# Kernel tuning notes

Measured on AMD Instinct MI355X. Metric: run time of the kernel, lower is better.

Reference implementation:

```python
"""One inference step of a 2-layer hybrid streaming encoder trunk (parallel gated branches).

Each layer is one sub-layer with sandwich RMSNorm and adaLN conditioning:
  shift, scale, gate = silu(c) @ W_ada + b_ada
  h   = RMSNorm_pre(x) * (1 + scale) + shift
  z   = h @ W_in   (single combined projection; columns partitioned among all branches)
  A: multi-scale trailing mean pooling minus token (4 groups, windows 2/4/8/16), per-group linear, per-channel scale
  B: spatial gating unit on 128-position chunks, u * (tril(W_s) LN(v) + b), 4 channel groups
  C: gated linear attention (GLA) with low-rank data-dependent decay, per-token causal, blocked form
  every branch output * silu(its own gate path) -> branch projection to D_MODEL
  m   = sum_i sigmoid(gm_i) * branch_i ;  out = m @ W_out
  x   = x + gate * RMSNorm_post(out)

Inputs:
  x_prompt (BATCH, SEQ, D_MODEL), x_sample (DEC_BATCH, DEC_SEQ, D_MODEL)
  state_pool (DEPTH, DEC_BATCH, POOL_HIST, D_A)      last 15 pooling-branch input rows
  state_gla  (DEPTH, DEC_BATCH, GLA_HEADS, GLA_DK, GLA_DV)  GLA recurrent state
  c_prompt (BATCH, D_MODEL), c_sample (DEC_BATCH, D_MODEL)
  weights stacked with a leading DEPTH axis.
Outputs (tuple):
  y_prompt          (BATCH, SEQ, D_MODEL)
  y_sample          (DEC_BATCH, DEC_SEQ, D_MODEL)
  new_pool_prompt   (DEPTH, BATCH, POOL_HIST, D_A)
  new_gla_prompt    (DEPTH, BATCH, GLA_HEADS, GLA_DK, GLA_DV)
  new_pool_sample   (DEPTH, DEC_BATCH, POOL_HIST, D_A)
  new_gla_sample    (DEPTH, DEC_BATCH, GLA_HEADS, GLA_DK, GLA_DV)
  new_sgu_v_sample  (DEPTH, DEC_BATCH, DEC_SEQ, D_B)   normalised v rows of the open 128-chunk
"""
import jax, jax.numpy as jnp
from jax import lax
import numpy as np

D_MODEL = 1024
BATCH = 8
SEQ = 2048
DEPTH = 2
DEC_BATCH = 8
DEC_SEQ = 64
PAST_LEN = 2048

CHUNK = 64
EPS = 1e-6
N_BRANCH = 3
POOL_WINDOWS = (2, 4, 8, 16)
POOL_GROUPS = 4
POOL_GW = D_MODEL // 8
D_A = POOL_GROUPS * POOL_GW
POOL_HIST = 16 - 1
SGU_LEN = 128
SGU_GROUPS = 4
D_B = D_MODEL // 2
SGU_GW = D_B // SGU_GROUPS
GLA_HEADS = 4
GLA_DK = D_MODEL // 2 // GLA_HEADS
GLA_DV = D_MODEL // GLA_HEADS
D_CK = GLA_HEADS * GLA_DK
D_CV = GLA_HEADS * GLA_DV
GLA_RANK = 16
GLA_NORMALIZER = 16.0
GLA_BLOCK = CHUNK // 4
SPLIT_SIZES = (D_A, D_A, D_B, D_B, D_B, D_CK, D_CK, D_CV, D_CV, GLA_RANK, N_BRANCH * D_MODEL)
D_IN = 2 * D_A + 3 * D_B + 2 * D_CK + 2 * D_CV + GLA_RANK + N_BRANCH * D_MODEL


def rmsnorm(x, g):
    xf = x.astype(jnp.float32)
    y = xf * lax.rsqrt(jnp.mean(xf * xf, axis=-1, keepdims=True) + EPS)
    return (y * g.astype(jnp.float32)).astype(x.dtype)


def layernorm(x, g):
    xf = x.astype(jnp.float32)
    mu = jnp.mean(xf, axis=-1, keepdims=True)
    xc = xf - mu
    y = xc * lax.rsqrt(jnp.mean(xc * xc, axis=-1, keepdims=True) + EPS)
    return (y * g.astype(jnp.float32)).astype(x.dtype)


def split_cols(z):
    idx = [int(i) for i in np.cumsum(SPLIT_SIZES)[:-1]]
    return jnp.split(z, idx, axis=-1)


def ada_modulation(c, w, b):
    mod = (jax.nn.silu(c) @ w + b)[:, None, :]
    shift, scale, gate = jnp.split(mod, 3, axis=-1)
    return shift, scale, gate


def pool_mixer(a, hist, pos0, pool_w, pool_scale):
    """a (B,T,D_A), hist (B,POOL_HIST,D_A) rows before a. Trailing means via cumulative sums."""
    B, T, _ = a.shape
    full = jnp.concatenate([hist, a], axis=1)
    ff = full.astype(jnp.float32)
    cs = jnp.concatenate([jnp.zeros((B, 1, D_A), jnp.float32), jnp.cumsum(ff, axis=1)], axis=1)
    end = cs[:, POOL_HIST + 1:]
    pos = pos0 + jnp.arange(T)
    means = []
    for gi, w in enumerate(POOL_WINDOWS):
        sl = slice(gi * POOL_GW, (gi + 1) * POOL_GW)
        start = cs[:, POOL_HIST + 1 - w: POOL_HIST + 1 - w + T, sl]
        cnt = jnp.minimum(w, pos + 1).astype(jnp.float32)[None, :, None]
        means.append((end[..., sl] - start) / cnt)
    d = (jnp.concatenate(means, axis=-1) - ff[:, POOL_HIST:]).astype(a.dtype)
    d = d.reshape(B, T, POOL_GROUPS, POOL_GW)
    y = jnp.einsum('btgc,gcd->btgd', d, pool_w).reshape(B, T, D_A) * pool_scale
    new_hist = full[:, -POOL_HIST:]
    return y, new_hist


def sgu_mixer(u, v, norm_g, w_s, b_s):
    """u, v (B,T,D_B); T frames start a 128-aligned chunk (T multiple of 128 or T <= 128)."""
    B, T, _ = v.shape
    L = min(T, SGU_LEN)
    nc = T // L
    vn = layernorm(v, norm_g)
    vr = vn.reshape(B, nc, L, SGU_GROUPS, SGU_GW)
    wm = jnp.tril(w_s[:, :L, :L])
    bias = b_s[:, :L].T[None, None, :, :, None]
    s = jnp.einsum('gij,bnjgc->bnigc', wm, vr) + bias
    return u * s.reshape(B, T, D_B), vn


def gla_scan(q, k, v, log_a, s0):
    """Per-token GLA: S_t = diag(a_t) S_{t-1} + k_t^T v_t, o_t = q_t S_t, swept in GLA_BLOCK blocks.
    q,k,log_a (B,T,H,DK), v (B,T,H,DV), s0 (B,H,DK,DV)."""
    B, T = q.shape[0], q.shape[1]
    pad = (-T) % GLA_BLOCK
    padt = lambda t: jnp.pad(t.astype(jnp.float32), ((0, 0), (0, pad), (0, 0), (0, 0)))

    def to_blocks(t):
        Tp, H, X = t.shape[1], t.shape[2], t.shape[3]
        return t.reshape(B, Tp // GLA_BLOCK, GLA_BLOCK, H, X).transpose(1, 0, 3, 2, 4)

    qb, kb, vb, gb = (to_blocks(padt(t)) for t in (q, k, v, log_a))
    mask = jnp.tril(jnp.ones((GLA_BLOCK, GLA_BLOCK), bool))[:, :, None]

    def step(S, inp):
        qi, ki, vi, gi = inp
        bc = jnp.cumsum(gi, axis=2)
        diff = bc[:, :, :, None, :] - bc[:, :, None, :, :]
        decay = jnp.where(mask, jnp.exp(jnp.where(mask, diff, 0.0)), 0.0)
        att = jnp.einsum('bhid,bhjd,bhijd->bhij', qi, ki, decay)
        o = jnp.einsum('bhij,bhjv->bhiv', att, vi) + jnp.einsum('bhid,bhdv->bhiv', qi * jnp.exp(bc), S)
        blast = bc[:, :, -1]
        kdec = ki * jnp.exp(blast[:, :, None, :] - bc)
        S = jnp.exp(blast)[..., None] * S + jnp.einsum('bhjd,bhjv->bhdv', kdec, vi)
        return S, o

    s_fin, ob = lax.scan(step, s0.astype(jnp.float32), (qb, kb, vb, gb))
    o = ob.transpose(1, 0, 3, 2, 4).reshape(B, T + pad, GLA_HEADS, GLA_DV)[:, :T]
    return o.astype(v.dtype), s_fin.astype(s0.dtype)


def mixer_layer(x, c, pool_hist, gla_state, pos0, lp):
    (ada_w, ada_b, pre_g, post_g, w_in, pool_w, pool_scale, sgu_g, sgu_w, sgu_b,
     wa2, ba, gla_g, w_oa, w_ob, w_oc, w_out) = lp
    B, T, _ = x.shape
    shift, scale, gate = ada_modulation(c, ada_w, ada_b)
    h = rmsnorm(x, pre_g) * (1.0 + scale) + shift
    z = h @ w_in
    a, g_a, u, v_b, g_b, q, k, v_c, g_c, z_lr, g_m = split_cols(z)
    y_a, new_hist = pool_mixer(a, pool_hist, pos0, pool_w, pool_scale)
    y_a = y_a * jax.nn.silu(g_a)
    y_b, v_rows = sgu_mixer(u, v_b, sgu_g, sgu_w, sgu_b)
    y_b = y_b * jax.nn.silu(g_b)
    log_a = jax.nn.log_sigmoid((z_lr @ wa2 + ba).astype(jnp.float32)) / GLA_NORMALIZER
    heads = lambda t, d: t.reshape(B, T, GLA_HEADS, d)
    o, new_state = gla_scan(heads(q, GLA_DK) * (GLA_DK ** -0.5), heads(k, GLA_DK),
                            heads(v_c, GLA_DV), heads(log_a, GLA_DK), gla_state)
    y_c = rmsnorm(o, gla_g).reshape(B, T, D_CV) * jax.nn.silu(g_c)
    gm = jax.nn.sigmoid(g_m)
    m = (gm[..., :D_MODEL] * (y_a @ w_oa)
         + gm[..., D_MODEL:2 * D_MODEL] * (y_b @ w_ob)
         + gm[..., 2 * D_MODEL:] * (y_c @ w_oc))
    out = m @ w_out
    x = x + gate * rmsnorm(out, post_g)
    return x, new_hist, new_state, v_rows


def setup_inputs(seed: int = 0) -> dict:
    key = jax.random.key(seed)
    ks = jax.random.split(key, 26)
    nrm = lambda k, shape, s: jax.random.normal(k, shape, jnp.float32) * s
    D = D_MODEL
    return {
        "x_prompt": nrm(ks[0], (BATCH, SEQ, D), 1.0),
        "x_sample": nrm(ks[1], (DEC_BATCH, DEC_SEQ, D), 1.0),
        "state_pool": nrm(ks[2], (DEPTH, DEC_BATCH, POOL_HIST, D_A), 1.0),
        "state_gla": nrm(ks[3], (DEPTH, DEC_BATCH, GLA_HEADS, GLA_DK, GLA_DV), 1.0),
        "c_prompt": nrm(ks[4], (BATCH, D), 1.0),
        "c_sample": nrm(ks[5], (DEC_BATCH, D), 1.0),
        "ada_w": nrm(ks[6], (DEPTH, D, 3 * D), 0.3 * D ** -0.5),
        "ada_b": nrm(ks[7], (DEPTH, 3 * D), 0.1),
        "pre_norm_g": 1.0 + nrm(ks[8], (DEPTH, D), 0.05),
        "post_norm_g": 1.0 + nrm(ks[9], (DEPTH, D), 0.05),
        "w_in": nrm(ks[10], (DEPTH, D, D_IN), D ** -0.5),
        "pool_w": nrm(ks[11], (DEPTH, POOL_GROUPS, POOL_GW, POOL_GW), POOL_GW ** -0.5),
        "pool_scale": 1.0 + nrm(ks[12], (DEPTH, D_A), 0.1),
        "sgu_norm_g": 1.0 + nrm(ks[13], (DEPTH, D_B), 0.05),
        "sgu_w": nrm(ks[14], (DEPTH, SGU_GROUPS, SGU_LEN, SGU_LEN), SGU_LEN ** -0.5),
        "sgu_b": 1.0 + nrm(ks[15], (DEPTH, SGU_GROUPS, SGU_LEN), 0.1),
        "gla_wa2": nrm(ks[16], (DEPTH, GLA_RANK, D_CK), GLA_RANK ** -0.5),
        "gla_ba": nrm(ks[17], (DEPTH, D_CK), 0.1),
        "gla_norm_g": 1.0 + nrm(ks[18], (DEPTH, GLA_DV), 0.05),
        "w_oa": nrm(ks[19], (DEPTH, D_A, D), D_A ** -0.5),
        "w_ob": nrm(ks[20], (DEPTH, D_B, D), D_B ** -0.5),
        "w_oc": nrm(ks[21], (DEPTH, D_CV, D), D_CV ** -0.5),
        "w_out": nrm(ks[22], (DEPTH, D, D), D ** -0.5),
    }


def reference(x_prompt, x_sample, state_pool, state_gla, c_prompt, c_sample,
              ada_w, ada_b, pre_norm_g, post_norm_g, w_in, pool_w, pool_scale,
              sgu_norm_g, sgu_w, sgu_b, gla_wa2, gla_ba, gla_norm_g,
              w_oa, w_ob, w_oc, w_out):
    params = (ada_w, ada_b, pre_norm_g, post_norm_g, w_in, pool_w, pool_scale,
              sgu_norm_g, sgu_w, sgu_b, gla_wa2, gla_ba, gla_norm_g,
              w_oa, w_ob, w_oc, w_out)
    xp, xs = x_prompt, x_sample
    bp = xp.shape[0]
    pool_p, gla_p, pool_s, gla_s, sgu_s = [], [], [], [], []
    for l in range(DEPTH):
        lp = tuple(p[l] for p in params)
        hist0 = jnp.zeros((bp, POOL_HIST, D_A), xp.dtype)
        s0 = jnp.zeros((bp, GLA_HEADS, GLA_DK, GLA_DV), state_gla.dtype)
        xp, hp, sp, _ = mixer_layer(xp, c_prompt, hist0, s0, 0, lp)
        xs, hs, ss, vs = mixer_layer(xs, c_sample, state_pool[l], state_gla[l], PAST_LEN, lp)
        pool_p.append(hp)
        gla_p.append(sp)
        pool_s.append(hs)
        gla_s.append(ss)
        sgu_s.append(vs)
    new_pool_prompt = jnp.stack(pool_p)
    new_gla_prompt = jnp.stack(gla_p)
    new_pool_sample = jnp.stack(pool_s)
    new_gla_sample = jnp.stack(gla_s)
    new_sgu_v_sample = jnp.stack(sgu_s)
    return (xp, xs, new_pool_prompt, new_gla_prompt, new_pool_sample, new_gla_sample, new_sgu_v_sample)
```

## Files before the change

kernel.hip:

```cpp
#include <hip/hip_runtime.h>
#include <cstdio>
#include <cstdint>

#ifndef MK_N_LAUNCHES
#define MK_N_LAUNCHES 1
#endif

namespace pg8 {
#define PG8_LAS __attribute__((address_space(3)))
typedef unsigned short bf16_t;
typedef short bf16x8 __attribute__((ext_vector_type(8)));
typedef float f32x4 __attribute__((ext_vector_type(4)));
typedef unsigned u32x4 __attribute__((ext_vector_type(4)));
constexpr int BM = 256, BK = 64, HALF = 128, HTB = HALF * BK * 2, STAGE_BYTES = 8 * HTB, NXCD = 8, WGM = 8;

__host__ __device__ __forceinline__ int lds_byte(int r, int c) { const int st = (r >> 4) * 2 + (c >> 5), rr = r & 15, cc = c & 31, ob = rr * 64 + cc * 2; return st * 1024 + (ob ^ (((ob >> 9) & 1) << 5)); }
__host__ __device__ __forceinline__ void stage_rc(int b, int& R, int& C) { const int st = b / 1024, sb = b % 1024, swz = sb ^ (((sb >> 9) & 1) << 5); R = (st >> 1) * 16 + swz / 64; C = (st & 1) * 32 + (swz % 64) / 2; }
__host__ __device__ __forceinline__ int perm32(int rho) { const int n = rho >> 4, i = rho & 15; return 8 * (i >> 2) + 4 * n + (i & 3); }

struct Unit { int pm, pn; };
struct Gemm { const bf16_t* A; const bf16_t* Bt; int lda, ldb, K; };

struct StaticOrder {
    int nM, nN, nwg, G, c;
    __host__ __device__ void init(int nM_, int nN_, int G_, int c_) { nM = nM_; nN = nN_; nwg = nM * nN; G = G_; c = c_; }
    __host__ __device__ bool next(int i, Unit& u) const {
        const long L = (long)i * G + c; if (L >= nwg) return false;
        int wgid = (int)L; { const int q = nwg / NXCD, r = nwg % NXCD, xcd = wgid % NXCD, off = wgid / NXCD; wgid = (xcd < r ? xcd * (q + 1) : r * (q + 1) + (xcd - r) * q) + off; }
        const int nig = WGM * nN, gid = wgid / nig, fm = gid * WGM, gsz = (nM - fm) < WGM ? (nM - fm) : WGM;
        u.pm = fm + ((wgid % nig) % gsz); u.pn = (wgid % nig) / gsz; return true;
    }
};

typedef float f32x2_t __attribute__((ext_vector_type(2))); typedef __bf16 bf16x2_t __attribute__((ext_vector_type(2)));
__device__ __forceinline__ unsigned cvt_pk_bf16(float lo, float hi) { f32x2_t v = {lo, hi}; bf16x2_t b = __builtin_convertvector(v, bf16x2_t); return __builtin_bit_cast(unsigned, b); }
__device__ __forceinline__ float bflo(unsigned w) { return __uint_as_float(w << 16); }
__device__ __forceinline__ float bfhi(unsigned w) { return __uint_as_float(w & 0xffff0000u); }
__device__ __forceinline__ float sigmoidf_(float x) { return __builtin_amdgcn_rcpf(1.0f + __builtin_amdgcn_exp2f(-1.4426950408889634f * x)); }

struct EpiZ {
    static constexpr bool PERM = true, AFTER_DRAIN = false, KHOOK = false;
    bf16_t* Z; int ldz; float* pool_p; float* pool_s;
    __device__ __forceinline__ void operator()(const f32x4 (&acc)[2][2][4][2], const Unit& u, int wr, int wc, int fr, int fq) const {
        const int row0 = u.pm * BM + wr * 64 + fr, col0 = u.pn * BM + wc * 32 + 8 * fq;
#pragma unroll
        for (int ai = 0; ai < 2; ++ai)
#pragma unroll
            for (int m = 0; m < 4; ++m) {
                const int r = row0 + ai * HALF + m * 16; bf16_t* rowp = Z + (size_t)r * ldz + col0;
                float* prow = nullptr;
                if (u.pn < 2) {
                    if (r < 16384) { const int t = r & 2047; if (t >= 2033) prow = pool_p + (size_t)((r >> 11) * 15 + (t - 2033)) * 512; }
                    else { const int rs = r - 16384, t = rs & 63; if (t >= 49) prow = pool_s + (size_t)((rs >> 6) * 15 + (t - 49)) * 512; }
                }
#pragma unroll
                for (int bj = 0; bj < 2; ++bj) {
                    const f32x4 v0 = acc[ai][bj][m][0], v1 = acc[ai][bj][m][1];
                    u32x4 w; w.x = cvt_pk_bf16(v0[0], v0[1]); w.y = cvt_pk_bf16(v0[2], v0[3]); w.z = cvt_pk_bf16(v1[0], v1[1]); w.w = cvt_pk_bf16(v1[2], v1[3]);
                    *(u32x4*)(rowp + bj * HALF) = w;
                    if (prow) { *(f32x4*)(prow + col0 + bj * HALF) = v0; *(f32x4*)(prow + col0 + bj * HALF + 4) = v1; }
                }
            }
    }
};
struct EpiGm {
    static constexpr bool PERM = true, AFTER_DRAIN = false, KHOOK = false;
    bf16_t* Z; int ldz;
    __device__ __forceinline__ void operator()(const f32x4 (&acc)[2][2][4][2], const Unit& u, int wr, int wc, int fr, int fq) const {
        const int row0 = u.pm * BM + wr * 64 + fr, col0 = u.pn * BM + wc * 32 + 8 * fq;
#pragma unroll
        for (int ai = 0; ai < 2; ++ai)
#pragma unroll
            for (int m = 0; m < 4; ++m) {
                bf16_t* rowp = Z + (size_t)(row0 + ai * HALF + m * 16) * ldz + col0;
#pragma unroll
                for (int bj = 0; bj < 2; ++bj) {
                    const f32x4 v0 = acc[ai][bj][m][0], v1 = acc[ai][bj][m][1];
                    u32x4 w; w.x = cvt_pk_bf16(sigmoidf_(v0[0]), sigmoidf_(v0[1])); w.y = cvt_pk_bf16(sigmoidf_(v0[2]), sigmoidf_(v0[3]));
                    w.z = cvt_pk_bf16(sigmoidf_(v1[0]), sigmoidf_(v1[1])); w.w = cvt_pk_bf16(sigmoidf_(v1[2]), sigmoidf_(v1[3]));
                    *(u32x4*)(rowp + bj * HALF) = w;
                }
            }
    }
};
struct EpiMerge {
    static constexpr bool PERM = true, AFTER_DRAIN = false, KHOOK = true;
    const bf16_t* G; int ldg; bf16_t* Mo; int ldm;
    __device__ __forceinline__ void khook(f32x4 (&acc)[2][2][4][2], const Unit& u, int t, int wr, int wc, int fr, int fq) const {
        if (t != 8 && t != 16) return;
        const int br = (t == 8) ? 0 : 1;
        asm volatile("" : "+v"(fr), "+v"(fq));
        const int row0 = u.pm * BM + wr * 64 + fr, col0 = u.pn * BM + wc * 32 + 8 * fq;
#pragma unroll
        for (int ai = 0; ai < 2; ++ai)
#pragma unroll
            for (int m = 0; m < 4; ++m) {
                const bf16_t* gp = G + (size_t)(row0 + ai * HALF + m * 16) * ldg + br * 1024 + col0;
#pragma unroll
                for (int bj = 0; bj < 2; ++bj) {
                    const u32x4 nu = *(const u32x4*)(gp + bj * HALF), de = *(const u32x4*)(gp + 1024 + bj * HALF);
                    f32x4 r0, r1;
                    r0[0] = bflo(nu.x) * __builtin_amdgcn_rcpf(bflo(de.x)); r0[1] = bfhi(nu.x) * __builtin_amdgcn_rcpf(bfhi(de.x));
                    r0[2] = bflo(nu.y) * __builtin_amdgcn_rcpf(bflo(de.y)); r0[3] = bfhi(nu.y) * __builtin_amdgcn_rcpf(bfhi(de.y));
                    r1[0] = bflo(nu.z) * __builtin_amdgcn_rcpf(bflo(de.z)); r1[1] = bfhi(nu.z) * __builtin_amdgcn_rcpf(bfhi(de.z));
                    r1[2] = bflo(nu.w) * __builtin_amdgcn_rcpf(bflo(de.w)); r1[3] = bfhi(nu.w) * __builtin_amdgcn_rcpf(bfhi(de.w));
                    acc[ai][bj][m][0] *= r0; acc[ai][bj][m][1] *= r1;
                }
                asm volatile("" ::: "memory");
            }
    }
    __device__ __forceinline__ void operator()(const f32x4 (&acc)[2][2][4][2], const Unit& u, int wr, int wc, int fr, int fq) const {
        const int row0 = u.pm * BM + wr * 64 + fr, col0 = u.pn * BM + wc * 32 + 8 * fq;
#pragma unroll
        for (int ai = 0; ai < 2; ++ai)
#pragma unroll
            for (int m = 0; m < 4; ++m) {
                const int r = row0 + ai * HALF + m * 16;
                const bf16_t* gp = G + (size_t)r * ldg + 2048 + col0; bf16_t* rowp = Mo + (size_t)r * ldm + col0;
#pragma unroll
                for (int bj = 0; bj < 2; ++bj) {
                    const u32x4 g = *(const u32x4*)(gp + bj * HALF);
                    const f32x4 v0 = acc[ai][bj][m][0], v1 = acc[ai][bj][m][1];
                    u32x4 w; w.x = cvt_pk_bf16(v0[0] * bflo(g.x), v0[1] * bfhi(g.x)); w.y = cvt_pk_bf16(v0[2] * bflo(g.y), v0[3] * bfhi(g.y));
                    w.z = cvt_pk_bf16(v1[0] * bflo(g.z), v1[1] * bfhi(g.z)); w.w = cvt_pk_bf16(v1[2] * bflo(g.w), v1[3] * bfhi(g.w));
                    *(u32x4*)(rowp + bj * HALF) = w;
                }
            }
    }
};
struct EpiF32 {
    static constexpr bool PERM = false, AFTER_DRAIN = false, KHOOK = false;
    float* C; int ldc;
    __device__ __forceinline__ void operator()(const f32x4 (&acc)[2][2][4][2], const Unit& u, int wr, int wc, int fr, int fq) const {
        const int row0 = u.pm * BM + wr * 64 + fr, col0 = u.pn * BM + wc * 32 + 4 * fq;
#pragma unroll
        for (int ai = 0; ai < 2; ++ai)
#pragma unroll
            for (int m = 0; m < 4; ++m) { float* rowp = C + (size_t)(row0 + ai * HALF + m * 16) * ldc + col0;
#pragma unroll
                for (int bj = 0; bj < 2; ++bj)
#pragma unroll
                    for (int n = 0; n < 2; ++n) *(f32x4*)(rowp + bj * HALF + n * 16) = acc[ai][bj][m][n]; }
    }
};

template <class Epi, class Sched, bool ALIGN_EPI>
__device__ __forceinline__ void gemm_phase(PG8_LAS unsigned char* lds, const Gemm g, const Sched& S, const Epi& E) {
    int tid_ = threadIdx.x; asm volatile("" : "+v"(tid_));
    const int tid = tid_, wid = __builtin_amdgcn_readfirstlane(tid >> 6), lane = tid & 63, wr = wid >> 2, wc = wid & 3, fr = lane & 15, fq = lane >> 4;
    const int K = g.K, nt = K / BK;
    unsigned voffA[2], voffB[2];
#pragma unroll
    for (int i = 0; i < 2; ++i) { int R, C; stage_rc(tid * 16 + i * 8192, R, C); const int Rb = Epi::PERM ? ((R & ~31) + perm32(R & 31)) : R;
        voffA[i] = (unsigned)(R * g.lda + C) * 2u; voffB[i] = (unsigned)(Rb * g.ldb + C) * 2u; }
    const size_t kstep = (size_t)(BK * 2);
    const size_t hstepA = (size_t)HALF * g.lda * 2, hstepB = (size_t)HALF * g.ldb * 2;
    const size_t tstepA = 2 * hstepA, tstepB = 2 * hstepB;
    const unsigned ldsw = (unsigned)wid * 1024u;
    const int aoff = lds_byte(wr * 64 + fr, fq * 8), boff = lds_byte(wc * 32 + fr, fq * 8);
#define PG8_SA(b, h) (((b) * 2 + (h)) * HTB)
#define PG8_SB(b, h) ((4 + (b) * 2 + (h)) * HTB)
#define PG8_STAGE(bufoff, gbase, voff) do { _Pragma("unroll") for (int _i = 0; _i < 2; ++_i) \
        __builtin_amdgcn_global_load_lds((const unsigned*)((const char*)(gbase) + (voff)[_i]), (PG8_LAS unsigned*)(lds + (bufoff) + ldsw + _i * 8192), 16, 0, 0); } while (0)
#define PG8_LDA(dst, b, h) do { _Pragma("unroll") for (int m = 0; m < 4; ++m) _Pragma("unroll") for (int k = 0; k < 2; ++k) dst[m][k] = *(const PG8_LAS bf16x8*)(lds + PG8_SA(b, h) + aoff + m * 2048 + k * 1024); } while (0)
#define PG8_LDB(dst, b, h) do { _Pragma("unroll") for (int n = 0; n < 2; ++n) _Pragma("unroll") for (int k = 0; k < 2; ++k) dst[n][k] = *(const PG8_LAS bf16x8*)(lds + PG8_SB(b, h) + boff + n * 2048 + k * 1024); } while (0)
#define PG8_MMA(ai, bj, At, Bt) do { __builtin_amdgcn_s_setprio(1); _Pragma("unroll") for (int m = 0; m < 4; ++m) _Pragma("unroll") for (int n = 0; n < 2; ++n) _Pragma("unroll") for (int k = 0; k < 2; ++k) \
        acc[ai][bj][m][n] = __builtin_amdgcn_mfma_f32_16x16x32_bf16(Bt[n][k], At[m][k], acc[ai][bj][m][n], 0, 0, 0); __builtin_amdgcn_s_setprio(0); } while (0)
#define PG8_WAIT_V(n) asm volatile("s_waitcnt vmcnt(" #n ")" ::: "memory")
#define PG8_WAIT_L(n) asm volatile("s_waitcnt lgkmcnt(" #n ")" ::: "memory")
#define PG8_BAR __builtin_amdgcn_s_barrier()
#define PG8_SCHED __builtin_amdgcn_sched_barrier(0)
    Unit cur, nxt; int ui = 0;
    if (!S.next(0, cur)) return;
    f32x4 acc[2][2][4][2];
#pragma unroll
    for (int a = 0; a < 2; ++a)
#pragma unroll
        for (int b = 0; b < 2; ++b)
#pragma unroll
            for (int m = 0; m < 4; ++m)
#pragma unroll
                for (int n = 0; n < 2; ++n) acc[a][b][m][n] = (f32x4){0.f, 0.f, 0.f, 0.f};
    bf16x8 At[4][2], B0[2][2], B1[2][2];
    const char* cA = (const char*)g.A + (size_t)cur.pm * tstepA; const char* cB = (const char*)g.Bt + (size_t)cur.pn * tstepB;
    PG8_STAGE(PG8_SB(0, 0), cB, voffB); PG8_STAGE(PG8_SB(0, 1), cB + hstepB, voffB); PG8_STAGE(PG8_SA(0, 0), cA, voffA); PG8_STAGE(PG8_SA(0, 1), cA + hstepA, voffA);
    if (wr == 1) PG8_BAR;
    PG8_WAIT_V(2); PG8_BAR;
    PG8_STAGE(PG8_SB(1, 0), cB + kstep, voffB); PG8_STAGE(PG8_SA(1, 0), cA + kstep, voffA); PG8_STAGE(PG8_SB(1, 1), cB + hstepB + kstep, voffB);
    PG8_WAIT_V(6); PG8_BAR;
    for (;;) {
        const bool has_next = S.next(ui + 1, nxt);
        const char* nA = has_next ? (const char*)g.A + (size_t)nxt.pm * tstepA : cA; const char* nB = has_next ? (const char*)g.Bt + (size_t)nxt.pn * tstepB : cB;
        for (int t = 0; t < nt; t += 2) {
            const bool last = (t == nt - 2);
            const char* a1 = cA + (size_t)(t + 1) * kstep;
            const char* a2 = last ? nA : cA + (size_t)(t + 2) * kstep; const char* b2 = last ? nB : cB + (size_t)(t + 2) * kstep;
            const char* a3 = a2 + kstep; const char* b3 = b2 + kstep;
            if constexpr (Epi::KHOOK) E.khook(acc, cur, t, wr, wc, fr, fq);
            PG8_LDB(B0, 0, 0); PG8_LDB(B1, 0, 1); PG8_SCHED; PG8_LDA(At, 0, 0); PG8_STAGE(PG8_SA(1, 1), a1 + hstepA, voffA);
            PG8_WAIT_V(8); PG8_WAIT_L(0); PG8_BAR; PG8_MMA(0, 0, At, B0); PG8_MMA(0, 1, At, B1); PG8_BAR; PG8_SCHED;
            PG8_LDA(At, 0, 1); PG8_STAGE(PG8_SB(0, 0), b2, voffB); PG8_STAGE(PG8_SB(0, 1), b2 + hstepB, voffB); PG8_STAGE(PG8_SA(0, 0), a2, voffA);
            PG8_WAIT_V(8); PG8_WAIT_L(0); PG8_BAR; PG8_MMA(1, 0, At, B0); PG8_MMA(1, 1, At, B1); PG8_BAR; PG8_SCHED;
            PG8_LDB(B0, 1, 0); PG8_LDB(B1, 1, 1); PG8_SCHED; PG8_LDA(At, 1, 0); PG8_STAGE(PG8_SA(0, 1), a2 + hstepA, voffA);
            PG8_WAIT_V(8); PG8_WAIT_L(0); PG8_BAR; PG8_MMA(0, 0, At, B0); PG8_MMA(0, 1, At, B1); PG8_BAR; PG8_SCHED;
            PG8_LDA(At, 1, 1); PG8_STAGE(PG8_SB(1, 0), b3, voffB); PG8_STAGE(PG8_SB(1, 1), b3 + hstepB, voffB); PG8_STAGE(PG8_SA(1, 0), a3, voffA);
            PG8_WAIT_V(8); PG8_WAIT_L(0); PG8_BAR; PG8_MMA(1, 0, At, B0); PG8_MMA(1, 1, At, B1); PG8_BAR; PG8_SCHED;
        }
        if constexpr (ALIGN_EPI) { if (wr == 0) PG8_BAR; }
        E(acc, cur, wr, wc, fr, fq);
        if (!has_next) break;
#pragma unroll
        for (int a = 0; a < 2; ++a)
#pragma unroll
            for (int b = 0; b < 2; ++b)
#pragma unroll
                for (int m = 0; m < 4; ++m)
#pragma unroll
                    for (int n = 0; n < 2; ++n) acc[a][b][m][n] = (f32x4){0.f, 0.f, 0.f, 0.f};
        cur = nxt; cA = nA; cB = nB; ++ui;
        if constexpr (ALIGN_EPI) { if (wr == 1) PG8_BAR; }
    }
    PG8_WAIT_V(0);
    if constexpr (!ALIGN_EPI) { if (wr == 0) PG8_BAR; }
    PG8_BAR;
#undef PG8_SA
#undef PG8_SB
#undef PG8_STAGE
#undef PG8_LDA
#undef PG8_LDB
#undef PG8_MMA
#undef PG8_WAIT_V
#undef PG8_WAIT_L
#undef PG8_BAR
#undef PG8_SCHED
}
}

constexpr int NWAVES = 8;
constexpr int DM = 1024, MP = 16384, MS = 512, MT = MP + MS;
constexpr int SEQ = 2048, DSEQ = 64, DEPTH = 2, NB = 8;
constexpr int D_IN = 8720;
constexpr int ZP = 5632;
constexpr int CA = 0, CU = 512, CVB = 1024, CQ = 1536, CK = 2048, CGC = 2560, CGA = 3584, CGB = 4096, CVC = 4608, CY = 3584;
constexpr int N1A = 5632, N1B = 3072, N1 = N1A + N1B;
constexpr float EPS = 1e-6f;
constexpr size_t O_YP = 0, O_YS = 16777216, O_PP = 17301504, O_GP = 17424384, O_PS = 19521536, O_GS = 19644416, O_SV = 21741568, O_END = 22265856;

constexpr size_t MiB = 1u << 20;
constexpr size_t WS_CTL = 0, CTL_ZERO_BYTES = 64 * 1024;
constexpr size_t WS_MOD = 1 * MiB;
constexpr size_t WS_SGUW = 1 * MiB + 512 * 1024;
constexpr size_t WS_PWT = 1 * MiB + 768 * 1024;
constexpr size_t WS_ZLR = 2 * MiB;
constexpr size_t WS_WLR = 3 * MiB + 512 * 1024;
constexpr size_t WS_WLRB = 3 * MiB + 640 * 1024;
constexpr size_t WS_W1 = 4 * MiB;
constexpr size_t WS_WCAT = 38 * MiB;
constexpr size_t WS_WOUT = 46 * MiB;
constexpr size_t WS_XN = 50 * MiB;
constexpr size_t WS_Z = 83 * MiB;
constexpr size_t WS_ABUF = WS_Z + (size_t)MT * ZP * 2;
constexpr size_t WS_DEC = WS_ABUF + (size_t)1056 * 5120;
constexpr size_t WS_END = WS_DEC + (size_t)1056 * 512;
static_assert(WS_ZLR + (size_t)MT * 16 * 4 <= WS_WLR && WS_W1 + (size_t)2 * N1 * 1024 * 2 <= WS_WCAT && WS_WCAT + (size_t)2 * 1024 * 2048 * 2 <= WS_WOUT && WS_WOUT + (size_t)2 * 1024 * 1024 * 2 <= WS_XN && WS_XN + (size_t)MT * 1024 * 2 <= WS_Z, "ws map");
constexpr int CW_TMO = 0, CW_BAR = 4096;

constexpr int RING_BYTES = 131072, LDSCTL_OFF = RING_BYTES, MISC_OFF = LDSCTL_OFF + 320, LDS_BYTES = 147456;

#define GAS __attribute__((address_space(1)))
#define LAS __attribute__((address_space(3)))
typedef unsigned short bf16;
typedef unsigned v4u __attribute__((ext_vector_type(4)));
typedef unsigned v2u __attribute__((ext_vector_type(2)));
typedef float f32x4 __attribute__((ext_vector_type(4)));
typedef GAS unsigned gu32;
#define RLX_AGENT __ATOMIC_RELAXED, __HIP_MEMORY_SCOPE_AGENT
#define LDS_WAIT() asm volatile("s_waitcnt lgkmcnt(0)" ::: "memory")
__device__ __forceinline__ unsigned f2bf(float f) { unsigned u = __builtin_bit_cast(unsigned, f); return (u + 0x7fffu + ((u >> 16) & 1u)) >> 16; }
__device__ __forceinline__ unsigned pk2(float lo, float hi) { return f2bf(lo) | (f2bf(hi) << 16); }
__device__ __forceinline__ float bf2f(bf16 v) { return __uint_as_float((unsigned)v << 16); }
__device__ __forceinline__ float siluf_(float x) { return x * __builtin_amdgcn_rcpf(1.0f + __expf(-x)); }

#define XB_TMO      128
#define XB_XCNT(j)  (256  + 64 * (j))
#define XB_XSUB(j)  (1280 + 64 * (j))
#define XB_XGEN(j)  (2304 + 64 * (j))
#define XB_TOP      3328
#define XB_TOPGEN   3392
#define XCD_BAR_WORDS 3456
#define XB_SPIN_CAP (1u << 18)
__device__ __forceinline__ unsigned xb_ld(unsigned* p)              { return __hip_atomic_load(p, __ATOMIC_RELAXED, __HIP_MEMORY_SCOPE_AGENT); }
__device__ __forceinline__ unsigned xb_add(unsigned* p, unsigned v) { return __hip_atomic_fetch_add(p, v, __ATOMIC_RELAXED, __HIP_MEMORY_SCOPE_AGENT); }
__device__ __forceinline__ unsigned xb_xcc_id() { return (unsigned)__builtin_amdgcn_s_getreg((3 << 11) | 20) & 0xFu; }
#define XB_SPIN(cond, bar) do { unsigned _sp = 0; while (cond) { __builtin_amdgcn_s_sleep(1); \
    if ((++_sp & 255u) == 0u) { if (xb_ld(&(bar)[XB_TMO])) break; if (_sp > XB_SPIN_CAP) { atomicAdd(&(bar)[XB_TMO], 1u); break; } } } } while (0)
struct XcdBarrier { unsigned* bar; unsigned x; volatile LAS unsigned* st; };
__device__ __forceinline__ XcdBarrier xcd_barrier_post(unsigned* bar, volatile LAS unsigned* st) {
    XcdBarrier b; b.bar = bar; b.x = xb_xcc_id(); b.st = st;
    if (threadIdx.x == 0) (void)xb_add(&bar[XB_XCNT(b.x)], 1u);
    return b;
}
__device__ __forceinline__ void xcd_barrier_complete(unsigned* bar, unsigned x, unsigned& nloc, unsigned& nx) {
    const unsigned G = gridDim.x * gridDim.y * gridDim.z;
    unsigned sum, cnt, mine, sp = 0u;
    for (;;) {
        sum = 0u; cnt = 0u; mine = 0u;
#pragma unroll
        for (unsigned j = 0; j < 16; ++j) { const unsigned c = xb_ld(&bar[XB_XCNT(j)]); sum += c; cnt += (c > 0u) ? 1u : 0u; mine = (j == x) ? c : mine; }
        if (sum == G) break;
        __builtin_amdgcn_s_sleep(1);
        if ((++sp & 255u) == 0u) { if (xb_ld(&bar[XB_TMO])) break; if (sp > XB_SPIN_CAP) { atomicAdd(&bar[XB_TMO], 1u); break; } }
    }
    nloc = mine > 0u ? mine : 1u; nx = cnt > 0u ? cnt : 1u;
}
__device__ __forceinline__ void xcd_barrier(const XcdBarrier& b) {
    asm volatile("s_waitcnt vmcnt(0)" ::: "memory");
    __syncthreads();
    if (threadIdx.x == 0) {
        unsigned* bar = b.bar;
        __builtin_amdgcn_s_waitcnt(0);
        unsigned nloc = b.st[0], nx = b.st[1];
        if (nloc == 0u) { xcd_barrier_complete(bar, b.x, nloc, nx); b.st[0] = nloc; b.st[1] = nx; }
        const unsigned old = xb_add(&bar[XB_XSUB(b.x)], 1u);
        const unsigned gen = old / nloc;
        if (old + 1u == (gen + 1u) * nloc) {
            __builtin_amdgcn_fence(__ATOMIC_RELEASE, "agent");
            asm volatile("s_waitcnt vmcnt(0)" ::: "memory");
            const unsigned og = xb_add(&bar[XB_TOP], 1u);
            const unsigned tg = og / nx;
            if (og + 1u == (tg + 1u) * nx) xb_add(&bar[XB_TOPGEN], 1u);
            else XB_SPIN(xb_ld(&bar[XB_TOPGEN]) == tg, bar);
            __builtin_amdgcn_fence(__ATOMIC_ACQUIRE, "agent");
            xb_add(&bar[XB_XGEN(b.x)], 1u);
            asm volatile("s_waitcnt vmcnt(0)" ::: "memory");
        } else {
            XB_SPIN(xb_ld(&bar[XB_XGEN(b.x)]) == gen, bar);
            __builtin_amdgcn_fence(__ATOMIC_ACQUIRE, "agent");
            asm volatile("s_waitcnt vmcnt(0)" ::: "memory");
        }
    }
    __syncthreads();
}

__device__ __forceinline__ int opq(int x) { asm volatile("" : "+v"(x)); return x; }
struct Frame {
    LAS unsigned char* lds;
    int tid, lane, wave, vcu, G;
};
__device__ __forceinline__ float wave_sum(float v) {
    v += __int_as_float(__builtin_amdgcn_ds_swizzle(__float_as_int(v), 0x041F));
    v += __int_as_float(__builtin_amdgcn_ds_swizzle(__float_as_int(v), 0x081F));
    v += __int_as_float(__builtin_amdgcn_ds_swizzle(__float_as_int(v), 0x101F));
    v += __int_as_float(__builtin_amdgcn_ds_swizzle(__float_as_int(v), 0x201F));
    v += __int_as_float(__builtin_amdgcn_ds_swizzle(__float_as_int(v), 0x401F));
    const auto rr = __builtin_amdgcn_permlane32_swap(__float_as_uint(v), __float_as_uint(v), false, false);
    return __uint_as_float(rr[0]) + __uint_as_float(rr[1]);
}
enum { I_XP = 0, I_XS, I_SPOOL, I_SGLA, I_CP, I_CS, I_ADAW, I_ADAB, I_PREG, I_POSTG, I_WIN, I_POOLW, I_POOLS, I_SGUG, I_SGUW, I_SGUB, I_WA2, I_BA, I_GLAG, I_WOA, I_WOB, I_WOC, I_WOUT, N_IN };
struct Args { const float* in[N_IN]; float* out; unsigned char* ws; int ph_lo, ph_hi, li, pad; };

__device__ __forceinline__ void transpose_item(const float* src, int ldsrc, bf16* dst, int ldd, LAS float* scr, int lane) {
#pragma unroll 8
    for (int i = 0; i < 32; ++i) { const int kk = 2 * i + (lane >> 5); scr[kk * 33 + (lane & 31)] = src[(size_t)kk * ldsrc + (lane & 31)]; }
    LDS_WAIT(); asm volatile("" ::: "memory");
    const int c = lane & 7;
#pragma unroll
    for (int j = 0; j < 4; ++j) { const int n = (lane >> 3) + 8 * j; const LAS float* s = scr + (8 * c) * 33 + n;
        v4u o; o.x = pk2(s[0 * 33], s[1 * 33]); o.y = pk2(s[2 * 33], s[3 * 33]); o.z = pk2(s[4 * 33], s[5 * 33]); o.w = pk2(s[6 * 33], s[7 * 33]);
        *(GAS v4u*)(dst + (size_t)n * ldd + 8 * c) = o; }
    LDS_WAIT(); asm volatile("" ::: "memory");
}
__device__ __forceinline__ int w1_src_col(int n) {
    if (n < 512) return n;
    if (n < 1024) return 1024 + (n - 512);
    if (n < 1536) return 1536 + (n - 1024);
    if (n < 2048) return 2560 + (n - 1536);
    if (n < 2560) return 3072 + (n - 2048);
    if (n < 3584) return 4608 + (n - 2560);
    if (n < 4096) return 512 + (n - 3584);
    if (n < 4608) return 2048 + (n - 4096);
    if (n < 5632) return 3584 + (n - 4608);
    return 5648 + (n - 5632);
}
__device__ __forceinline__ int batch_of_row(int m) { return m < MP ? (m >> 11) : 8 + ((m - MP) >> 6); }

__device__ __forceinline__ void xn_row(const float* xrow, const float* g, const float* mod  , bf16* orow, int lane) {
    const GAS f32x4* xr = (const GAS f32x4*)xrow + lane;
    f32x4 v[4]; float s = 0.f;
#pragma unroll
    for (int j = 0; j < 4; ++j) { v[j] = xr[64 * j]; s += (v[j].x * v[j].x + v[j].y * v[j].y) + (v[j].z * v[j].z + v[j].w * v[j].w); }
    const float rstd = 1.0f / sqrtf(wave_sum(s) * (1.f / DM) + EPS);
    GAS unsigned long long* o8 = (GAS unsigned long long*)orow + lane;
#pragma unroll
    for (int j = 0; j < 4; ++j) {
        const int c = 4 * lane + 256 * j;
        const f32x4 gg = *(const f32x4*)(g + c), sh = *(const f32x4*)(mod + c), sc = *(const f32x4*)(mod + 1024 + c);
        const f32x4 h = (v[j] * rstd) * gg * (sc + 1.0f) + sh;
        o8[64 * j] = (unsigned long long)pk2(h.x, h.y) | ((unsigned long long)pk2(h.z, h.w) << 32);
    }
}

constexpr int NPH = 18;

__global__ void __launch_bounds__(NWAVES * 64, 2) mk_fwd(Args args) {
    extern __shared__ __attribute__((aligned(16))) unsigned char lds[];
    Frame F;
    F.lds = (LAS unsigned char*)lds;
    volatile LAS unsigned* MISC = (volatile LAS unsigned*)(F.lds + MISC_OFF);
    F.tid = threadIdx.x; F.lane = F.tid & 63; F.wave = __builtin_amdgcn_readfirstlane(F.tid >> 6);
    F.G = gridDim.x; { const int bx = blockIdx.x; F.vcu = (F.G % 8 == 0) ? (bx % 8) * (F.G / 8) + bx / 8 : bx; }
    unsigned char* ws = args.ws;
    gu32* ctl = (gu32*)(ws + WS_CTL);
    for (int u = F.tid; u < (LDS_BYTES - LDSCTL_OFF) / 4; u += NWAVES * 64) ((LAS unsigned*)(F.lds + LDSCTL_OFF))[u] = 0u;
    __syncthreads();
    XcdBarrier bar; bar.bar = (unsigned*)(ctl + CW_BAR); bar.x = 0; bar.st = nullptr;
    if (MK_N_LAUNCHES == 1) bar = xcd_barrier_post((unsigned*)(ctl + CW_BAR), MISC + 8);
#define GRID_BAR() do { if (MK_N_LAUNCHES == 1) xcd_barrier(bar); } while (0)
    const int lo = args.ph_lo, hi = args.ph_hi;
#ifndef ABLMASK
#define ABLMASK 0xffff
#endif
#define IN(k) (lo <= (k) && (k) < hi)
#define PHASE_BEGIN() do { F.tid = opq((int)threadIdx.x); F.lane = F.tid & 63; } while (0)
#define KON(b) ((ABLMASK >> (b)) & 1)
    float* mod_all = (float*)(ws + WS_MOD);
    float* zlr = (float*)(ws + WS_ZLR);
    float* wlr_all = (float*)(ws + WS_WLR);
    bf16* XN = (bf16*)(ws + WS_XN);
    bf16* Z = (bf16*)(ws + WS_Z);
    float* OUTF = (float*)(ws + WS_Z);
    float* dout = args.out;
    const int gw = F.vcu * NWAVES + F.wave, NGW = F.G * NWAVES;

    if (KON(0) && IN(0)) {
        PHASE_BEGIN();
        LAS float* scr = (LAS float*)(F.lds + F.wave * 16384);
        constexpr int I_W1 = (1024 / 64) * (N1 / 32);
        constexpr int I_OA = (512 / 64) * 32, I_OC = (1024 / 64) * 32, I_OUT = (1024 / 64) * 32;
        constexpr int PER_L = I_W1 + 2 * I_OA + I_OC + I_OUT;
        for (int it = gw; it < 2 * PER_L; it += NGW) {
            const int l = it / PER_L; int r = it % PER_L;
            if (r < I_W1) { const int nb = r % (N1 / 32), kb = r / (N1 / 32); const int n0 = 32 * nb, k0 = 64 * kb;
                transpose_item(args.in[I_WIN] + (size_t)l * 1024 * D_IN + (size_t)k0 * D_IN + w1_src_col(n0), D_IN, (bf16*)(ws + WS_W1) + ((size_t)l * N1 + n0) * 1024 + k0, 1024, scr, F.lane); continue; }
            r -= I_W1;
            bf16* wcat = (bf16*)(ws + WS_WCAT) + (size_t)l * 1024 * 2048;
            if (r < I_OA) { const int nb = r % 32, kb = r / 32; transpose_item(args.in[I_WOA] + (size_t)l * 512 * 1024 + (size_t)(64 * kb) * 1024 + 32 * nb, 1024, wcat + (size_t)(32 * nb) * 2048 + 64 * kb, 2048, scr, F.lane); continue; }
            r -= I_OA;
            if (r < I_OA) { const int nb = r % 32, kb = r / 32; transpose_item(args.in[I_WOB] + (size_t)l * 512 * 1024 + (size_t)(64 * kb) * 1024 + 32 * nb, 1024, wcat + (size_t)(32 * nb) * 2048 + 512 + 64 * kb, 2048, scr, F.lane); continue; }
            r -= I_OA;
            if (r < I_OC) { const int nb = r % 32, kb = r / 32; transpose_item(args.in[I_WOC] + (size_t)l * 1024 * 1024 + (size_t)(64 * kb) * 1024 + 32 * nb, 1024, wcat + (size_t)(32 * nb) * 2048 + 1024 + 64 * kb, 2048, scr, F.lane); continue; }
            r -= I_OC;
            { const int nb = r % 32, kb = r / 32; transpose_item(args.in[I_WOUT] + (size_t)l * 1024 * 1024 + (size_t)(64 * kb) * 1024 + 32 * nb, 1024, (bf16*)(ws + WS_WOUT) + (size_t)l * 1024 * 1024 + (size_t)(32 * nb) * 1024 + 64 * kb, 1024, scr, F.lane); }
        }
        for (int i = blockIdx.x * 512 + F.tid; i < 2 * 4 * 128 * 128; i += F.G * 512) {
            const int jj = i & 127, ii = (i >> 7) & 127, lg = i >> 14;
            ((bf16*)(ws + WS_SGUW))[i] = (bf16)f2bf(jj <= ii ? args.in[I_SGUW][i] : 0.f);
            ((bf16*)(ws + WS_PWT))[i] = (bf16)f2bf(args.in[I_POOLW][(size_t)lg * 16384 + jj * 128 + ii]);
        }
        for (int i = blockIdx.x * 512 + F.tid; i < 2 * 16 * 1024; i += F.G * 512) { const int l = i >> 14, r = (i >> 10) & 15, k = i & 1023; ((bf16*)(ws + WS_WLRB))[i] = (bf16)f2bf(args.in[I_WIN][(size_t)l * 1024 * D_IN + (size_t)k * D_IN + 5632 + r]); }
        for (int i = blockIdx.x * 512 + F.tid; i < 2 * 16 * 1024; i += F.G * 512) { const int l = i >> 14, r = (i >> 10) & 15, k = i & 1023; wlr_all[i] = args.in[I_WIN][(size_t)l * 1024 * D_IN + (size_t)k * D_IN + 5632 + r]; }
        __syncthreads();
        LAS float* sc = (LAS float*)F.lds;
        LAS float* part = (LAS float*)(F.lds + 65536);
        for (int it = F.vcu; it < 2 * 48; it += F.G) {
            const int l = it / 48, j0 = (it % 48) * 64;
            for (int i = F.tid; i < 16 * 1024; i += 512) { const int bi = i >> 10, k = i & 1023; const float cv = bi < 8 ? args.in[I_CP][bi * 1024 + k] : args.in[I_CS][(bi - 8) * 1024 + k]; sc[i] = siluf_(cv); }
            __syncthreads();
            float a[16];
#pragma unroll
            for (int b = 0; b < 16; ++b) a[b] = 0.f;
            const float* wp = args.in[I_ADAW] + (size_t)l * 1024 * 3072 + j0 + F.lane;
            for (int k = F.wave * 128; k < F.wave * 128 + 128; ++k) {
                const float w = wp[(size_t)k * 3072];
#pragma unroll
                for (int b = 0; b < 16; ++b) a[b] += sc[b * 1024 + k] * w;
            }
#pragma unroll
            for (int b = 0; b < 16; ++b) part[(F.wave * 16 + b) * 64 + F.lane] = a[b];
            __syncthreads();
            for (int i = F.tid; i < 16 * 64; i += 512) { const int b = i >> 6, j = i & 63; float s = 0.f;
#pragma unroll
                for (int w = 0; w < 8; ++w) s += part[(w * 16 + b) * 64 + j];
                mod_all[((size_t)l * 16 + b) * 3072 + j0 + j] = s + args.in[I_ADAB][l * 3072 + j0 + j]; }
            __syncthreads();
        }
        GRID_BAR();
    }
    if (KON(1) && IN(1)) {
        PHASE_BEGIN();
        for (int m = gw; m < MT; m += NGW) {
            const float* xrow = m < MP ? args.in[I_XP] + (size_t)m * DM : args.in[I_XS] + (size_t)(m - MP) * DM;
            xn_row(xrow, args.in[I_PREG], mod_all + (size_t)batch_of_row(m) * 3072, XN + (size_t)m * DM, F.lane);
        }
        GRID_BAR();
    }
    for (int l = 0; l < DEPTH; ++l) {
        const int pb = 2 + 8 * l;
        const float* mod_l = mod_all + (size_t)l * 16 * 3072;
        const bf16* W1 = (const bf16*)(ws + WS_W1) + (size_t)l * N1 * 1024;
        if (KON(2) && IN(pb + 0)) {
        PHASE_BEGIN();
            {
                const bf16* wl = (const bf16*)(ws + WS_WLRB) + (size_t)l * 16 * 1024;
                const int fr = F.lane & 15, fq = F.lane >> 4;
                for (int tile = gw; tile < MT / 16; tile += NGW) {
                    const bf16* ap = XN + (size_t)(16 * tile + fr) * DM + 8 * fq; const bf16* bp = wl + (size_t)fr * 1024 + 8 * fq;
                    pg8::f32x4 acc = {0.f, 0.f, 0.f, 0.f};
#pragma unroll 8
                    for (int s = 0; s < 32; ++s) {
                        const pg8::bf16x8 af = *(const GAS pg8::bf16x8*)(ap + 32 * s), bf = *(const GAS pg8::bf16x8*)(bp + 32 * s);
                        acc = __builtin_amdgcn_mfma_f32_16x16x32_bf16(af, bf, acc, 0, 0, 0);
                    }
#pragma unroll
                    for (int e = 0; e < 4; ++e) zlr[(size_t)(16 * tile + 4 * fq + e) * 16 + fr] = acc[e];
                }
            }
            __syncthreads();
            pg8::Gemm g{XN, W1, 1024, 1024, 1024}; pg8::StaticOrder S; S.init(MT / 256, N1A / 256, F.G, (int)blockIdx.x);
            pg8::EpiZ E{Z, ZP, dout + O_PP + (size_t)l * NB * 15 * 512, dout + O_PS + (size_t)l * NB * 15 * 512};
            pg8::gemm_phase<pg8::EpiZ, pg8::StaticOrder, true>(F.lds, g, S, E);
            GRID_BAR();
        }
        if (KON(3) && IN(pb + 1)) {
        PHASE_BEGIN();
            {
                LAS float* at = (LAS float*)F.lds;
                LAS unsigned char* DT = F.lds + 79 * 128 * 4;
                const int fr = F.lane & 15, fq = F.lane >> 4;
                for (int it = F.vcu; it < (MT / 64) * 4; it += F.G) {
                    const int tile = it >> 2, g = it & 3, w = 2 << g;
                    const int m0 = tile * 64; const bool smp = m0 >= MP;
                    const int bb = smp ? ((m0 - MP) >> 6) : (m0 >> 11), t0 = smp ? 0 : (m0 & 2047), pos0 = smp ? SEQ : 0;
                    for (int i = F.tid; i < 79 * 16; i += 512) {
                        const int ri = i >> 4, p = i & 15, t = t0 - 15 + ri; f32x4 v0 = {0.f, 0.f, 0.f, 0.f}, v1 = v0;
                        if (t >= 0) { const v4u raw = *(const GAS v4u*)(Z + (size_t)(m0 - 15 + ri) * ZP + CA + g * 128 + 8 * p);
                            v0 = (f32x4){pg8::bflo(raw.x), pg8::bfhi(raw.x), pg8::bflo(raw.y), pg8::bfhi(raw.y)}; v1 = (f32x4){pg8::bflo(raw.z), pg8::bfhi(raw.z), pg8::bflo(raw.w), pg8::bfhi(raw.w)}; }
                        else if (smp) { const float* sp = args.in[I_SPOOL] + (((size_t)l * NB + bb) * 15 + (15 + t)) * 512 + g * 128 + 8 * p; v0 = *(const f32x4*)sp; v1 = *(const f32x4*)(sp + 4); }
                        *(LAS f32x4*)(at + ri * 128 + 8 * p) = v0; *(LAS f32x4*)(at + ri * 128 + 8 * p + 4) = v1;
                    }
                    __syncthreads();
                    {
                        const int tt = F.tid >> 3, c0 = 16 * (F.tid & 7);
                        const int pos = pos0 + t0 + tt; const float rc = 1.0f / (float)((pos + 1) < w ? (pos + 1) : w);
                        f32x4 s[4];
#pragma unroll
                        for (int q = 0; q < 4; ++q) s[q] = (f32x4){0.f, 0.f, 0.f, 0.f};
                        for (int k = 0; k < w; ++k) {
#pragma unroll
                            for (int q = 0; q < 4; ++q) s[q] += *(const LAS f32x4*)(at + (tt + 15 - k) * 128 + c0 + 4 * q);
                        }
                        unsigned pk[8];
#pragma unroll
                        for (int q = 0; q < 4; ++q) { const f32x4 a0 = *(const LAS f32x4*)(at + (tt + 15) * 128 + c0 + 4 * q); const f32x4 dd = s[q] * rc - a0; pk[2 * q] = pk2(dd.x, dd.y); pk[2 * q + 1] = pk2(dd.z, dd.w); }
                        *(LAS v4u*)(DT + tt * 272 + c0 * 2) = (v4u){pk[0], pk[1], pk[2], pk[3]}; *(LAS v4u*)(DT + tt * 272 + c0 * 2 + 16) = (v4u){pk[4], pk[5], pk[6], pk[7]};
                    }
                    __syncthreads();
                    {
                        const int ctw = F.wave;
                        const bf16* pwt = (const bf16*)(ws + WS_PWT) + ((size_t)(l * 4 + g) * 128 + 16 * ctw + fr) * 128 + 8 * fq;
                        pg8::bf16x8 pwf[4];
#pragma unroll
                        for (int s2 = 0; s2 < 4; ++s2) pwf[s2] = *(const GAS pg8::bf16x8*)(pwt + 32 * s2);
                        const f32x4 ps = *(const f32x4*)(args.in[I_POOLS] + l * 512 + g * 128 + 16 * ctw + 4 * fq);
#pragma unroll
                        for (int rt = 0; rt < 4; ++rt) {
                            pg8::f32x4 acc = {0.f, 0.f, 0.f, 0.f};
#pragma unroll
                            for (int s2 = 0; s2 < 4; ++s2) { const pg8::bf16x8 df = *(const LAS pg8::bf16x8*)(DT + (16 * rt + fr) * 272 + (32 * s2 + 8 * fq) * 2); acc = __builtin_amdgcn_mfma_f32_16x16x32_bf16(pwf[s2], df, acc, 0, 0, 0); }
                            bf16* p = Z + (size_t)(m0 + 16 * rt + fr) * ZP + CGA + g * 128 + 16 * ctw + 4 * fq;
                            const v2u graw = *(const GAS v2u*)p;
                            v2u o; o.x = pk2(acc[0] * ps.x * siluf_(pg8::bflo(graw.x)), acc[1] * ps.y * siluf_(pg8::bfhi(graw.x))); o.y = pk2(acc[2] * ps.z * siluf_(pg8::bflo(graw.y)), acc[3] * ps.w * siluf_(pg8::bfhi(graw.y)));
                            *(GAS v2u*)p = o;
                        }
                    }
                    __syncthreads();
                }
            }
            {
                LAS unsigned char* VN = F.lds;
                LAS unsigned char* WT = F.lds + 128 * 272;
                const int fr = F.lane & 15, fq = F.lane >> 4;
                for (int it = F.vcu; it < 136 * 4; it += F.G) {
                    const int ch = it >> 2, g = it & 3;
                    const bool smp = ch >= 128; const int L = smp ? 64 : 128, m0 = smp ? MP + (ch - 128) * 64 : ch * 128;
                    for (int i = F.tid; i < 2048; i += 512) { const int row = i >> 4, p = i & 15;
                        *(LAS v4u*)(WT + row * 272 + p * 16) = *(const GAS v4u*)((const bf16*)(ws + WS_SGUW) + ((size_t)(l * 4 + g) * 128 + row) * 128 + 8 * p); }
                    for (int j = F.wave; j < L; j += 8) {
                        const v4u raw = *(const GAS v4u*)(Z + (size_t)(m0 + j) * ZP + CVB + 8 * F.lane);
                        float x[8]; x[0] = pg8::bflo(raw.x); x[1] = pg8::bfhi(raw.x); x[2] = pg8::bflo(raw.y); x[3] = pg8::bfhi(raw.y); x[4] = pg8::bflo(raw.z); x[5] = pg8::bfhi(raw.z); x[6] = pg8::bflo(raw.w); x[7] = pg8::bfhi(raw.w);
                        float s = 0.f;
#pragma unroll
                        for (int e = 0; e < 8; ++e) s += x[e];
                        const float mu = wave_sum(s) * (1.f / 512.f); float q = 0.f;
#pragma unroll
                        for (int e = 0; e < 8; ++e) { x[e] -= mu; q += x[e] * x[e]; }
                        const float rstd = 1.0f / sqrtf(wave_sum(q) * (1.f / 512.f) + EPS);
                        if ((F.lane >> 4) == g) {
                            const int c0 = 8 * (F.lane & 15);
                            const f32x4 g0 = *(const f32x4*)(args.in[I_SGUG] + l * 512 + g * 128 + c0), g1 = *(const f32x4*)(args.in[I_SGUG] + l * 512 + g * 128 + c0 + 4);
                            const f32x4 y0 = (f32x4){x[0], x[1], x[2], x[3]} * rstd * g0, y1 = (f32x4){x[4], x[5], x[6], x[7]} * rstd * g1;
                            *(LAS v4u*)(VN + j * 272 + c0 * 2) = (v4u){pk2(y0.x, y0.y), pk2(y0.z, y0.w), pk2(y1.x, y1.y), pk2(y1.z, y1.w)};
                            if (smp) { float* dp = dout + O_SV + (((size_t)l * NB + (ch - 128)) * 64 + j) * 512 + g * 128 + c0; *(f32x4*)dp = y0; *(f32x4*)(dp + 4) = y1; }
                        }
                    }
                    __syncthreads();
                    {
                        const int ctw = F.wave;
                        pg8::bf16x8 vfr[4];
#pragma unroll
                        for (int s2 = 0; s2 < 4; ++s2) {
                            if (32 * s2 < L) {
                                typedef short v4i16_t __attribute__((ext_vector_type(4)));
                                const int q_ = fr >> 2, p_ = F.lane & 3;
                                const v4i16_t lo = __builtin_amdgcn_ds_read_tr16_b64_v4i16((LAS v4i16_t*)(VN + (32 * s2 + 8 * fq + q_) * 272 + (16 * ctw + 4 * p_) * 2));
                                const v4i16_t hi = __builtin_amdgcn_ds_read_tr16_b64_v4i16((LAS v4i16_t*)(VN + (32 * s2 + 8 * fq + 4 + q_) * 272 + (16 * ctw + 4 * p_) * 2));
                                vfr[s2] = (pg8::bf16x8){lo[0], lo[1], lo[2], lo[3], hi[0], hi[1], hi[2], hi[3]};
                            } else vfr[s2] = (pg8::bf16x8){0, 0, 0, 0, 0, 0, 0, 0};
                        }
#pragma unroll
                        for (int rt = 0; rt < 8; ++rt) {
                            if (16 * rt < L) {
                                pg8::f32x4 acc = {0.f, 0.f, 0.f, 0.f};
#pragma unroll
                                for (int s2 = 0; s2 < 4; ++s2) if (s2 <= (rt >> 1)) { const pg8::bf16x8 wf = *(const LAS pg8::bf16x8*)(WT + (16 * rt + fr) * 272 + (32 * s2 + 8 * fq) * 2); acc = __builtin_amdgcn_mfma_f32_16x16x32_bf16(vfr[s2], wf, acc, 0, 0, 0); }
                                const int i = 16 * rt + fr; const float bias = args.in[I_SGUB][(l * 4 + g) * 128 + i];
                                const size_t rb = (size_t)(m0 + i) * ZP + g * 128 + 16 * ctw + 4 * fq;
                                const v2u uraw = *(const GAS v2u*)(Z + rb + CU), graw = *(const GAS v2u*)(Z + rb + CGB);
                                v2u o; o.x = pk2(pg8::bflo(uraw.x) * (acc[0] + bias) * siluf_(pg8::bflo(graw.x)), pg8::bfhi(uraw.x) * (acc[1] + bias) * siluf_(pg8::bfhi(graw.x)));
                                o.y = pk2(pg8::bflo(uraw.y) * (acc[2] + bias) * siluf_(pg8::bflo(graw.y)), pg8::bfhi(uraw.y) * (acc[3] + bias) * siluf_(pg8::bfhi(graw.y)));
                                *(GAS v2u*)(Z + rb + CGB) = o;
                            }
                        }
                    }
                    __syncthreads();
                }
            }
            {
                constexpr int PQ = 272;
                LAS unsigned char* QT = F.lds;
                LAS unsigned char* KT = F.lds + 64 * PQ;
                LAS float* tot = (LAS float*)(F.lds + 2 * 64 * PQ);
                const int d = F.tid & 127, tg = __builtin_amdgcn_readfirstlane(F.tid >> 7);
                for (int it = F.vcu; it < 1056; it += F.G) {
                    const bool smp = it >= 1024; const int bh = smp ? it - 1024 : it >> 5, c = smp ? 0 : it & 31, bb = bh >> 2, h = bh & 3;
                    const int mb = (smp ? MP + bb * 64 : bb * SEQ) + c * 64;
                    float w2[16];
#pragma unroll
                    for (int r = 0; r < 16; ++r) w2[r] = args.in[I_WA2][(size_t)l * 16 * 512 + r * 512 + h * 128 + d];
                    const float bad = args.in[I_BA][l * 512 + h * 128 + d];
                    float bl[16], qv[16], kv[16]; float run = 0.f;
#pragma unroll
                    for (int i = 0; i < 16; ++i) {
                        const size_t m = (size_t)(mb + 16 * tg + i);
                        const float* zr = zlr + m * 16; float x = bad;
#pragma unroll
                        for (int r = 0; r < 16; ++r) x += zr[r] * w2[r];
                        const float ls = fminf(x, 0.f) - log1pf(__expf(-fabsf(x)));
                        run += ls * (1.0f / 16.0f); bl[i] = run;
                        qv[i] = bf2f(Z[m * ZP + CQ + h * 128 + d]); kv[i] = bf2f(Z[m * ZP + CK + h * 128 + d]);
                    }
                    tot[tg * 128 + d] = run;
                    asm volatile("s_waitcnt vmcnt(0)" ::: "memory");
                    __syncthreads();
                    float off = 0.f, total = 0.f;
#pragma unroll
                    for (int g2 = 0; g2 < 4; ++g2) { const float tv = tot[g2 * 128 + d]; total += tv; if (g2 < tg) off += tv; }
                    unsigned kp[8];
#pragma unroll
                    for (int i = 0; i < 16; ++i) {
                        const float b = off + bl[i]; const float eb = __expf(b);
                        const unsigned qb = f2bf(qv[i] * 0.08838834764831845f * eb), kb = f2bf(kv[i] * __expf(-b));
                        const int t = 16 * tg + i;
                        *(LAS bf16*)(QT + t * PQ + d * 2) = (bf16)qb; *(LAS bf16*)(KT + t * PQ + d * 2) = (bf16)kb;
                        Z[(size_t)(mb + t) * ZP + CQ + h * 128 + d] = (bf16)qb;
                        if (i & 1) kp[i >> 1] |= kb << 16; else kp[i >> 1] = kb;
                    }
                    {
                        bf16* kd = Z + (size_t)(mb + (d >> 1)) * ZP + CK + h * 128 + (d & 1) * 64 + 16 * tg;
                        *(v4u*)kd = (v4u){kp[0], kp[1], kp[2], kp[3]}; *(v4u*)(kd + 8) = (v4u){kp[4], kp[5], kp[6], kp[7]};
                    }
                    float* decg = (float*)(ws + WS_DEC) + (size_t)it * 128;
                    if (tg == 0) decg[d] = __expf(total);
                    __syncthreads();
                    {
                        const int lane = F.lane, rt = F.wave & 3, fr = lane & 15, fq = lane >> 4;
                        bf16* ab = (bf16*)(ws + WS_ABUF) + (size_t)it * 2560;
#pragma unroll
                        for (int cc = 0; cc < 2; ++cc) {
                            const int ct = 2 * (F.wave >> 2) + cc;
                            if (ct <= rt) {
                                pg8::f32x4 acc = {0.f, 0.f, 0.f, 0.f};
#pragma unroll
                                for (int s = 0; s < 4; ++s) {
                                    const pg8::bf16x8 kf = *(const LAS pg8::bf16x8*)(KT + (16 * ct + fr) * PQ + (32 * s + 8 * fq) * 2);
                                    const pg8::bf16x8 qf = *(const LAS pg8::bf16x8*)(QT + (16 * rt + fr) * PQ + (32 * s + 8 * fq) * 2);
                                    acc = __builtin_amdgcn_mfma_f32_16x16x32_bf16(kf, qf, acc, 0, 0, 0);
                                }
                                const int t = 16 * rt + fr, j0 = 16 * ct + 4 * fq;
                                v2u w;
                                w.x = pk2(j0 + 0 <= t ? acc[0] : 0.f, j0 + 1 <= t ? acc[1] : 0.f); w.y = pk2(j0 + 2 <= t ? acc[2] : 0.f, j0 + 3 <= t ? acc[3] : 0.f);
                                *(v2u*)(ab + (rt * (rt + 1) / 2 + ct) * 256 + fr * 16 + 4 * fq) = w;
                            }
                        }
                    }
                    __syncthreads();
                }
            }
            GRID_BAR();
        }
        if (KON(9) && IN(pb + 2)) {
        PHASE_BEGIN();
            constexpr int SB_A = 0, SB_Q = 9216, SB_KT = 26624, SB_V = 45056, SB_DEC = 50176, SB_SZ = 50688, SB_ST = 2 * SB_SZ, ST_SZ = 8704;
            constexpr int PA = 144, PQ2 = 272, PK = 144, PV = 80, PS = 272;
            const int tid = F.tid, lane = F.lane, fr = lane & 15, fq = lane >> 4;
            const int ct = F.wave & 1, rto = F.wave >> 1;
            for (int u = tid; u < 2 * SB_SZ / 16; u += 512) *(LAS v4u*)(F.lds + u * 16) = (v4u){0u, 0u, 0u, 0u};
            __syncthreads();
            for (int it = F.vcu; it < 512; it += F.G) {
                const bool smp = it >= 256; const int id = it & 255, bh = id >> 3, sl = id & 7, bb = bh >> 2, h = bh & 3;
                const int nch = smp ? 1 : 32, m0 = smp ? MP + bb * 64 : bb * SEQ, item0 = smp ? 1024 + bh : bh * 32;
                const int dvc = h * 256 + 32 * sl;
                pg8::f32x4 accS[2];
                float* sout = dout + (smp ? O_GS : O_GP) + (((size_t)l * NB + bb) * 4 + h) * 128 * 256 + 32 * sl + 16 * ct + fr;
                if (smp) {
                    const float* s0 = args.in[I_SGLA] + (((size_t)l * NB + bb) * 4 + h) * 128 * 256 + 32 * sl + 16 * ct + fr;
#pragma unroll
                    for (int k2 = 0; k2 < 2; ++k2)
#pragma unroll
                        for (int i = 0; i < 4; ++i) accS[k2][i] = s0[(size_t)(16 * (2 * rto + k2) + 4 * fq + i) * 256];
                } else { accS[0] = (pg8::f32x4){0.f, 0.f, 0.f, 0.f}; accS[1] = accS[0]; }
                v4u rA, rQ0, rQ1, rK0, rK1, rV; float rD;
                const int a_tau = tid >> 5, a_rt = (a_tau >= 6) ? 3 : (a_tau >= 3) ? 2 : (a_tau >= 1) ? 1 : 0, a_ct = a_tau - a_rt * (a_rt + 1) / 2, a_p = tid & 31;
#define SC_LOAD(cidx) do { const int mb_ = m0 + 64 * (cidx); const size_t itm_ = (size_t)(item0 + (cidx)); \
                    if (tid < 320) rA = *(const GAS v4u*)((const bf16*)(ws + WS_ABUF) + itm_ * 2560 + tid * 8); \
                    rQ0 = *(const GAS v4u*)(Z + (size_t)(mb_ + (tid >> 4)) * ZP + CQ + h * 128 + 8 * (tid & 15)); \
                    rQ1 = *(const GAS v4u*)(Z + (size_t)(mb_ + 32 + (tid >> 4)) * ZP + CQ + h * 128 + 8 * (tid & 15)); \
                    rK0 = *(const GAS v4u*)(Z + (size_t)(mb_ + (tid >> 4)) * ZP + CK + h * 128 + 8 * (tid & 15)); \
                    rK1 = *(const GAS v4u*)(Z + (size_t)(mb_ + 32 + (tid >> 4)) * ZP + CK + h * 128 + 8 * (tid & 15)); \
                    if (tid < 256) rV = *(const GAS v4u*)(Z + (size_t)(mb_ + (tid >> 2)) * ZP + CVC + dvc + 8 * (tid & 3)); \
                    if (tid < 128) rD = ((const float*)(ws + WS_DEC))[itm_ * 128 + tid]; } while (0)
#define SC_STORE(bufi) do { LAS unsigned char* B_ = F.lds + (bufi) * SB_SZ; \
                    if (tid < 320) *(LAS v4u*)(B_ + SB_A + (16 * a_rt + (a_p >> 1)) * PA + (16 * a_ct + 8 * (a_p & 1)) * 2) = rA; \
                    *(LAS v4u*)(B_ + SB_Q + (tid >> 4) * PQ2 + (tid & 15) * 16) = rQ0; *(LAS v4u*)(B_ + SB_Q + (32 + (tid >> 4)) * PQ2 + (tid & 15) * 16) = rQ1; \
                    { const int r0_ = tid >> 4, p_ = tid & 15; \
                      *(LAS v4u*)(B_ + SB_KT + (2 * r0_ + (p_ >> 3)) * PK + (p_ & 7) * 16) = rK0; *(LAS v4u*)(B_ + SB_KT + (2 * (32 + r0_) + (p_ >> 3)) * PK + (p_ & 7) * 16) = rK1; } \
                    if (tid < 256) *(LAS v4u*)(B_ + SB_V + (tid >> 2) * PV + (tid & 3) * 16) = rV; \
                    if (tid < 128) *(LAS float*)(B_ + SB_DEC + tid * 4) = rD; } while (0)
#define SC_PUBLISH(sti) do { LAS unsigned char* S_ = F.lds + SB_ST + (sti) * ST_SZ; \
                    _Pragma("unroll") for (int k2 = 0; k2 < 2; ++k2) { v2u w_; w_.x = pk2(accS[k2][0], accS[k2][1]); w_.y = pk2(accS[k2][2], accS[k2][3]); \
                        *(LAS v2u*)(S_ + (16 * ct + fr) * PS + (16 * (2 * rto + k2) + 4 * fq) * 2) = w_; } } while (0)
                SC_LOAD(0);
                SC_STORE(0);
                SC_PUBLISH(0);
                __syncthreads();
                for (int c = 0; c < nch; ++c) {
                    const int cb = c & 1;
                    if (c + 1 < nch) SC_LOAD(c + 1);
                    asm volatile("" ::: "memory");
                    LAS unsigned char* B = F.lds + cb * SB_SZ; LAS unsigned char* ST = F.lds + SB_ST + cb * ST_SZ;
                    pg8::bf16x8 vf[2];
#pragma unroll
                    for (int s = 0; s < 2; ++s) {
                        typedef short v4i16_t __attribute__((ext_vector_type(4)));
                        const int q_ = fr >> 2, p_ = lane & 3;
                        const v4i16_t lo = __builtin_amdgcn_ds_read_tr16_b64_v4i16((LAS v4i16_t*)(B + SB_V + (32 * s + 8 * fq + q_) * PV + (16 * ct + 4 * p_) * 2));
                        const v4i16_t hi = __builtin_amdgcn_ds_read_tr16_b64_v4i16((LAS v4i16_t*)(B + SB_V + (32 * s + 8 * fq + 4 + q_) * PV + (16 * ct + 4 * p_) * 2));
                        vf[s] = (pg8::bf16x8){lo[0], lo[1], lo[2], lo[3], hi[0], hi[1], hi[2], hi[3]};
                    }
                    pg8::f32x4 ao = {0.f, 0.f, 0.f, 0.f};
#pragma unroll
                    for (int s = 0; s < 2; ++s) {
                        const pg8::bf16x8 af = *(const LAS pg8::bf16x8*)(B + SB_A + (16 * rto + fr) * PA + (32 * s + 8 * fq) * 2);
                        ao = __builtin_amdgcn_mfma_f32_16x16x32_bf16(vf[s], af, ao, 0, 0, 0);
                    }
#pragma unroll
                    for (int s = 0; s < 4; ++s) {
                        const pg8::bf16x8 sf = *(const LAS pg8::bf16x8*)(ST + (16 * ct + fr) * PS + (32 * s + 8 * fq) * 2);
                        const pg8::bf16x8 qf = *(const LAS pg8::bf16x8*)(B + SB_Q + (16 * rto + fr) * PQ2 + (32 * s + 8 * fq) * 2);
                        ao = __builtin_amdgcn_mfma_f32_16x16x32_bf16(sf, qf, ao, 0, 0, 0);
                    }
                    {
                        v2u w; w.x = pk2(ao[0], ao[1]); w.y = pk2(ao[2], ao[3]);
                        *(GAS v2u*)(Z + (size_t)(m0 + 64 * c + 16 * rto + fr) * ZP + CVC + dvc + 16 * ct + 4 * fq) = w;
                    }
#pragma unroll
                    for (int k2 = 0; k2 < 2; ++k2) {
                        const int rt = 2 * rto + k2;
#pragma unroll
                        for (int s = 0; s < 2; ++s) {
                            const pg8::bf16x8 kf = *(const LAS pg8::bf16x8*)(B + SB_KT + (16 * rt + fr) * PK + (32 * s + 8 * fq) * 2);
                            accS[k2] = __builtin_amdgcn_mfma_f32_16x16x32_bf16(kf, vf[s], accS[k2], 0, 0, 0);
                        }
                        const pg8::f32x4 dc = *(const LAS pg8::f32x4*)(B + SB_DEC + (16 * rt + 4 * fq) * 4);
                        accS[k2] = accS[k2] * dc;
                    }
                    SC_PUBLISH(cb ^ 1);
                    asm volatile("" ::: "memory");
                    if (c + 1 < nch) SC_STORE(cb ^ 1);
                    __syncthreads();
                }
#pragma unroll
                for (int k2 = 0; k2 < 2; ++k2)
#pragma unroll
                    for (int i = 0; i < 4; ++i) sout[(size_t)(16 * (2 * rto + k2) + 4 * fq + i) * 256] = accS[k2][i];
#undef SC_LOAD
#undef SC_STORE
#undef SC_PUBLISH
            }
            GRID_BAR();
        }
        if (KON(4) && IN(pb + 3)) {
        PHASE_BEGIN();
            for (int m = gw; m < MT; m += NGW) {
                v2u raw[4], graw[4]; float ss[4];
#pragma unroll
                for (int h = 0; h < 4; ++h) { raw[h] = *(const GAS v2u*)(Z + (size_t)m * ZP + CVC + h * 256 + 4 * F.lane); graw[h] = *(const GAS v2u*)(Z + (size_t)m * ZP + CGC + h * 256 + 4 * F.lane); }
                const f32x4 gg = *(const f32x4*)(args.in[I_GLAG] + l * 256 + 4 * F.lane);
#pragma unroll
                for (int h = 0; h < 4; ++h) { const float o0 = pg8::bflo(raw[h].x), o1 = pg8::bfhi(raw[h].x), o2 = pg8::bflo(raw[h].y), o3 = pg8::bfhi(raw[h].y); ss[h] = wave_sum((o0 * o0 + o1 * o1) + (o2 * o2 + o3 * o3)); }
#pragma unroll
                for (int h = 0; h < 4; ++h) {
                    const float rstd = 1.0f / sqrtf(ss[h] * (1.f / 256.f) + EPS);
                    v2u w; w.x = pk2(pg8::bflo(raw[h].x) * rstd * gg.x * siluf_(pg8::bflo(graw[h].x)), pg8::bfhi(raw[h].x) * rstd * gg.y * siluf_(pg8::bfhi(graw[h].x)));
                    w.y = pk2(pg8::bflo(raw[h].y) * rstd * gg.z * siluf_(pg8::bflo(graw[h].y)), pg8::bfhi(raw[h].y) * rstd * gg.w * siluf_(pg8::bfhi(graw[h].y)));
                    *(GAS v2u*)(Z + (size_t)m * ZP + CVC + h * 256 + 4 * F.lane) = w;
                }
            }
            GRID_BAR();
        }
        if (KON(5) && IN(pb + 4)) {
        PHASE_BEGIN();
            pg8::Gemm g{XN, W1 + (size_t)N1A * 1024, 1024, 1024, 1024}; pg8::StaticOrder S; S.init(MT / 256, N1B / 256, F.G, (int)blockIdx.x);
            pg8::EpiGm E{Z, ZP};
            pg8::gemm_phase<pg8::EpiGm, pg8::StaticOrder, true>(F.lds, g, S, E);
            GRID_BAR();
        }
        if (KON(6) && IN(pb + 5)) {
        PHASE_BEGIN();
            pg8::Gemm g{Z + CY, (const bf16*)(ws + WS_WCAT) + (size_t)l * 1024 * 2048, ZP, 2048, 2048}; pg8::StaticOrder S; S.init(MT / 256, 4, F.G, (int)blockIdx.x);
            pg8::EpiMerge E{Z, ZP, XN, 1024};
            pg8::gemm_phase<pg8::EpiMerge, pg8::StaticOrder, true>(F.lds, g, S, E);
            GRID_BAR();
        }
        if (KON(7) && IN(pb + 6)) {
        PHASE_BEGIN();
            pg8::Gemm g{XN, (const bf16*)(ws + WS_WOUT) + (size_t)l * 1024 * 1024, 1024, 1024, 1024}; pg8::StaticOrder S; S.init(MT / 256, 4, F.G, (int)blockIdx.x);
            pg8::EpiF32 E{OUTF, 1024};
            pg8::gemm_phase<pg8::EpiF32, pg8::StaticOrder, true>(F.lds, g, S, E);
            GRID_BAR();
        }
        if (KON(8) && IN(pb + 7)) {
        PHASE_BEGIN();
            for (int m = gw; m < MT; m += NGW) {
                const float* xprev = (l == 0) ? (m < MP ? args.in[I_XP] + (size_t)m * DM : args.in[I_XS] + (size_t)(m - MP) * DM) : dout + (size_t)m * DM;
                const GAS f32x4* orow = (const GAS f32x4*)(OUTF + (size_t)m * DM) + F.lane;
                const float* modb = mod_l + (size_t)batch_of_row(m) * 3072;
                f32x4 v[4]; float s = 0.f;
#pragma unroll
                for (int j = 0; j < 4; ++j) { v[j] = orow[64 * j]; s += (v[j].x * v[j].x + v[j].y * v[j].y) + (v[j].z * v[j].z + v[j].w * v[j].w); }
                const float rstd = 1.0f / sqrtf(wave_sum(s) * (1.f / DM) + EPS);
                float s2 = 0.f;
#pragma unroll
                for (int j = 0; j < 4; ++j) {
                    const int c = 4 * F.lane + 256 * j;
                    const f32x4 pg = *(const f32x4*)(args.in[I_POSTG] + l * 1024 + c), gt = *(const f32x4*)(modb + 2048 + c), xp = *(const f32x4*)(xprev + c);
                    v[j] = xp + gt * ((v[j] * rstd) * pg);
                    *(f32x4*)(dout + (size_t)m * DM + c) = v[j];
                    s2 += (v[j].x * v[j].x + v[j].y * v[j].y) + (v[j].z * v[j].z + v[j].w * v[j].w);
                }
                if (l + 1 < DEPTH) {
                    const float rstd2 = 1.0f / sqrtf(wave_sum(s2) * (1.f / DM) + EPS);
                    const float* modn = mod_all + ((size_t)(l + 1) * 16 + batch_of_row(m)) * 3072;
                    GAS unsigned long long* o8 = (GAS unsigned long long*)(XN + (size_t)m * DM) + F.lane;
#pragma unroll
                    for (int j = 0; j < 4; ++j) {
                        const int c = 4 * F.lane + 256 * j;
                        const f32x4 gg = *(const f32x4*)(args.in[I_PREG] + (l + 1) * 1024 + c), sh = *(const f32x4*)(modn + c), sc = *(const f32x4*)(modn + 1024 + c);
                        const f32x4 hh = (v[j] * rstd2) * gg * (sc + 1.0f) + sh;
                        o8[64 * j] = (unsigned long long)pk2(hh.x, hh.y) | ((unsigned long long)pk2(hh.z, hh.w) << 32);
                    }
                }
            }
            if (l + 1 < DEPTH) GRID_BAR();
        }
    }
#undef IN
#undef GRID_BAR
}

extern "C" void kernel_launch(void* const* d_in, const int* in_sizes, int n_in, void* d_out, int out_size, void* d_ws, size_t ws_size, hipStream_t stream) {
    static int grid = 0;
    if (grid == 0) {
        if (n_in != N_IN || out_size != (int)O_END || ws_size < WS_END) { fprintf(stderr, "kernel_launch: unexpected shapes: n_in %d out %d ws %zu (need %zu)\n", n_in, out_size, ws_size, (size_t)WS_END); grid = -1; return; }
        int dev = 0, cus = 0;
        if (hipGetDevice(&dev) != hipSuccess || hipDeviceGetAttribute(&cus, hipDeviceAttributeMultiprocessorCount, dev) != hipSuccess) { grid = -1; return; }
        if (hipFuncSetAttribute((const void*)mk_fwd, hipFuncAttributeMaxDynamicSharedMemorySize, LDS_BYTES) != hipSuccess) { grid = -1; return; }
        grid = cus;
    }
    if (grid < 0) return;
    (void)hipMemsetAsync((char*)d_ws + WS_CTL, 0, CTL_ZERO_BYTES, stream);
    Args a{};
    for (int i = 0; i < N_IN; ++i) a.in[i] = (const float*)d_in[i];
    a.out = (float*)d_out; a.ws = (unsigned char*)d_ws;
#if MK_N_LAUNCHES == 1
    a.ph_lo = 0; a.ph_hi = NPH; a.li = 0;
    hipLaunchKernelGGL(mk_fwd, dim3(grid), dim3(NWAVES * 64), LDS_BYTES, stream, a);
#else
    for (int p = 0; p < NPH; ++p) { a.ph_lo = p; a.ph_hi = p + 1; a.li = p; hipLaunchKernelGGL(mk_fwd, dim3(grid), dim3(NWAVES * 64), LDS_BYTES, stream, a); }
#endif
}
```

Measured before the change: 1.786 ms.

## Vectorize transposes, process two rows per wave, restructure adaLN GEMV, reload kernargs

Several changes land together. The weight-transpose loads become float4 reads, and the RMSNorm/xn and residual phases handle two rows per wave to batch their loads and reductions. The adaLN GEMV is restructured to compute silu(c) once with 32-column tiles and a 16-way k split, and is offset to spread work across CUs. Some gate loads are hoisted ahead of the MFMA loops, and kernel arguments are re-read from the kernarg segment in each phase to relieve register pressure. DUPMASK/DUP_LO profiling knobs are also added, but they are inactive by default.

```diff
diff --git a/kernel.hip b/kernel.hip
--- a/kernel.hip
+++ b/kernel.hip
@@ -360,8 +360,12 @@
 struct Args { const float* in[N_IN]; float* out; unsigned char* ws; int ph_lo, ph_hi, li, pad; };
 
 __device__ __forceinline__ void transpose_item(const float* src, int ldsrc, bf16* dst, int ldd, LAS float* scr, int lane) {
-#pragma unroll 8
-    for (int i = 0; i < 32; ++i) { const int kk = 2 * i + (lane >> 5); scr[kk * 33 + (lane & 31)] = src[(size_t)kk * ldsrc + (lane & 31)]; }
+    f32x4 v[8];
+    const int kr = lane >> 3, nq = lane & 7;
+#pragma unroll
+    for (int i = 0; i < 8; ++i) v[i] = *(const GAS f32x4*)(src + (size_t)(8 * i + kr) * ldsrc + 4 * nq);
+#pragma unroll
+    for (int i = 0; i < 8; ++i) { LAS float* p = scr + (8 * i + kr) * 33 + 4 * nq; p[0] = v[i].x; p[1] = v[i].y; p[2] = v[i].z; p[3] = v[i].w; }
     LDS_WAIT(); asm volatile("" ::: "memory");
     const int c = lane & 7;
 #pragma unroll
@@ -384,19 +388,28 @@
 }
 __device__ __forceinline__ int batch_of_row(int m) { return m < MP ? (m >> 11) : 8 + ((m - MP) >> 6); }
 
-__device__ __forceinline__ void xn_row(const float* xrow, const float* g, const float* mod  , bf16* orow, int lane) {
-    const GAS f32x4* xr = (const GAS f32x4*)xrow + lane;
-    f32x4 v[4]; float s = 0.f;
-#pragma unroll
-    for (int j = 0; j < 4; ++j) { v[j] = xr[64 * j]; s += (v[j].x * v[j].x + v[j].y * v[j].y) + (v[j].z * v[j].z + v[j].w * v[j].w); }
-    const float rstd = 1.0f / sqrtf(wave_sum(s) * (1.f / DM) + EPS);
-    GAS unsigned long long* o8 = (GAS unsigned long long*)orow + lane;
+__device__ __forceinline__ void xn_rows2(const float* xrow0, const float* g, const float* mod  , bf16* orow0, int lane) {
+    f32x4 v[2][4]; float s[2];
+#pragma unroll
+    for (int r = 0; r < 2; ++r)
+#pragma unroll
+        for (int j = 0; j < 4; ++j) v[r][j] = ((const GAS f32x4*)(xrow0 + (size_t)r * DM) + lane)[64 * j];
+#pragma unroll
+    for (int r = 0; r < 2; ++r) { float a = 0.f;
+#pragma unroll
+        for (int j = 0; j < 4; ++j) a += (v[r][j].x * v[r][j].x + v[r][j].y * v[r][j].y) + (v[r][j].z * v[r][j].z + v[r][j].w * v[r][j].w);
+        s[r] = a; }
+    s[0] = wave_sum(s[0]); s[1] = wave_sum(s[1]);
 #pragma unroll
     for (int j = 0; j < 4; ++j) {
         const int c = 4 * lane + 256 * j;
         const f32x4 gg = *(const f32x4*)(g + c), sh = *(const f32x4*)(mod + c), sc = *(const f32x4*)(mod + 1024 + c);
-        const f32x4 h = (v[j] * rstd) * gg * (sc + 1.0f) + sh;
-        o8[64 * j] = (unsigned long long)pk2(h.x, h.y) | ((unsigned long long)pk2(h.z, h.w) << 32);
+#pragma unroll
+        for (int r = 0; r < 2; ++r) {
+            const float rstd = 1.0f / sqrtf(s[r] * (1.f / DM) + EPS);
+            const f32x4 h = (v[r][j] * rstd) * gg * (sc + 1.0f) + sh;
+            ((GAS unsigned long long*)(orow0 + (size_t)r * DM) + lane)[64 * j] = (unsigned long long)pk2(h.x, h.y) | ((unsigned long long)pk2(h.z, h.w) << 32);
+        }
     }
 }
 
@@ -409,30 +422,37 @@
     volatile LAS unsigned* MISC = (volatile LAS unsigned*)(F.lds + MISC_OFF);
     F.tid = threadIdx.x; F.lane = F.tid & 63; F.wave = __builtin_amdgcn_readfirstlane(F.tid >> 6);
     F.G = gridDim.x; { const int bx = blockIdx.x; F.vcu = (F.G % 8 == 0) ? (bx % 8) * (F.G / 8) + bx / 8 : bx; }
+    typedef const Args __attribute__((address_space(4)))* KArgs;
+    KArgs ka = (KArgs)__builtin_amdgcn_kernarg_segment_ptr();
     unsigned char* ws = args.ws;
     gu32* ctl = (gu32*)(ws + WS_CTL);
     for (int u = F.tid; u < (LDS_BYTES - LDSCTL_OFF) / 4; u += NWAVES * 64) ((LAS unsigned*)(F.lds + LDSCTL_OFF))[u] = 0u;
     __syncthreads();
     XcdBarrier bar; bar.bar = (unsigned*)(ctl + CW_BAR); bar.x = 0; bar.st = nullptr;
     if (MK_N_LAUNCHES == 1) bar = xcd_barrier_post((unsigned*)(ctl + CW_BAR), MISC + 8);
-#define GRID_BAR() do { if (MK_N_LAUNCHES == 1) xcd_barrier(bar); } while (0)
+#define GRID_BAR() do { if (MK_N_LAUNCHES == 1) { xcd_barrier(bar); if (REPS(15) == 2) xcd_barrier(bar); } } while (0)
     const int lo = args.ph_lo, hi = args.ph_hi;
 #ifndef ABLMASK
 #define ABLMASK 0xffff
 #endif
 #define IN(k) (lo <= (k) && (k) < hi)
-#define PHASE_BEGIN() do { F.tid = opq((int)threadIdx.x); F.lane = F.tid & 63; } while (0)
+#define PHASE_BEGIN() do { F.tid = opq((int)threadIdx.x); F.lane = F.tid & 63; unsigned long long kp_ = (unsigned long long)__builtin_amdgcn_kernarg_segment_ptr(); asm volatile("" : "+s"(kp_)); \
+        ka = (KArgs)kp_; ws = ka->ws; dout = ka->out; } while (0)
 #define KON(b) ((ABLMASK >> (b)) & 1)
-    float* mod_all = (float*)(ws + WS_MOD);
-    float* zlr = (float*)(ws + WS_ZLR);
-    float* wlr_all = (float*)(ws + WS_WLR);
-    bf16* XN = (bf16*)(ws + WS_XN);
-    bf16* Z = (bf16*)(ws + WS_Z);
-    float* OUTF = (float*)(ws + WS_Z);
+#ifndef DUPMASK
+#define DUPMASK 0
+#endif
+#define REPS(b) (((DUPMASK >> (b)) & 1) ? 2 : 1)
+#define mod_all ((float*)(ws + WS_MOD))
+#define zlr ((float*)(ws + WS_ZLR))
+#define wlr_all ((float*)(ws + WS_WLR))
+#define XN ((bf16*)(ws + WS_XN))
+#define Z ((bf16*)(ws + WS_Z))
+#define OUTF ((float*)(ws + WS_Z))
     float* dout = args.out;
     const int gw = F.vcu * NWAVES + F.wave, NGW = F.G * NWAVES;
 
-    if (KON(0) && IN(0)) {
+    if (KON(0) && IN(0)) for (int rep_ = 0; rep_ < REPS(0); ++rep_) {
         PHASE_BEGIN();
         LAS float* scr = (LAS float*)(F.lds + F.wave * 16384);
         constexpr int I_W1 = (1024 / 64) * (N1 / 32);
@@ -441,56 +461,57 @@
         for (int it = gw; it < 2 * PER_L; it += NGW) {
             const int l = it / PER_L; int r = it % PER_L;
             if (r < I_W1) { const int nb = r % (N1 / 32), kb = r / (N1 / 32); const int n0 = 32 * nb, k0 = 64 * kb;
-                transpose_item(args.in[I_WIN] + (size_t)l * 1024 * D_IN + (size_t)k0 * D_IN + w1_src_col(n0), D_IN, (bf16*)(ws + WS_W1) + ((size_t)l * N1 + n0) * 1024 + k0, 1024, scr, F.lane); continue; }
+                transpose_item(ka->in[I_WIN] + (size_t)l * 1024 * D_IN + (size_t)k0 * D_IN + w1_src_col(n0), D_IN, (bf16*)(ws + WS_W1) + ((size_t)l * N1 + n0) * 1024 + k0, 1024, scr, F.lane); continue; }
             r -= I_W1;
             bf16* wcat = (bf16*)(ws + WS_WCAT) + (size_t)l * 1024 * 2048;
-            if (r < I_OA) { const int nb = r % 32, kb = r / 32; transpose_item(args.in[I_WOA] + (size_t)l * 512 * 1024 + (size_t)(64 * kb) * 1024 + 32 * nb, 1024, wcat + (size_t)(32 * nb) * 2048 + 64 * kb, 2048, scr, F.lane); continue; }
+            if (r < I_OA) { const int nb = r % 32, kb = r / 32; transpose_item(ka->in[I_WOA] + (size_t)l * 512 * 1024 + (size_t)(64 * kb) * 1024 + 32 * nb, 1024, wcat + (size_t)(32 * nb) * 2048 + 64 * kb, 2048, scr, F.lane); continue; }
             r -= I_OA;
-            if (r < I_OA) { const int nb = r % 32, kb = r / 32; transpose_item(args.in[I_WOB] + (size_t)l * 512 * 1024 + (size_t)(64 * kb) * 1024 + 32 * nb, 1024, wcat + (size_t)(32 * nb) * 2048 + 512 + 64 * kb, 2048, scr, F.lane); continue; }
+            if (r < I_OA) { const int nb = r % 32, kb = r / 32; transpose_item(ka->in[I_WOB] + (size_t)l * 512 * 1024 + (size_t)(64 * kb) * 1024 + 32 * nb, 1024, wcat + (size_t)(32 * nb) * 2048 + 512 + 64 * kb, 2048, scr, F.lane); continue; }
             r -= I_OA;
-            if (r < I_OC) { const int nb = r % 32, kb = r / 32; transpose_item(args.in[I_WOC] + (size_t)l * 1024 * 1024 + (size_t)(64 * kb) * 1024 + 32 * nb, 1024, wcat + (size_t)(32 * nb) * 2048 + 1024 + 64 * kb, 2048, scr, F.lane); continue; }
+            if (r < I_OC) { const int nb = r % 32, kb = r / 32; transpose_item(ka->in[I_WOC] + (size_t)l * 1024 * 1024 + (size_t)(64 * kb) * 1024 + 32 * nb, 1024, wcat + (size_t)(32 * nb) * 2048 + 1024 + 64 * kb, 2048, scr, F.lane); continue; }
             r -= I_OC;
-            { const int nb = r % 32, kb = r / 32; transpose_item(args.in[I_WOUT] + (size_t)l * 1024 * 1024 + (size_t)(64 * kb) * 1024 + 32 * nb, 1024, (bf16*)(ws + WS_WOUT) + (size_t)l * 1024 * 1024 + (size_t)(32 * nb) * 1024 + 64 * kb, 1024, scr, F.lane); }
+            { const int nb = r % 32, kb = r / 32; transpose_item(ka->in[I_WOUT] + (size_t)l * 1024 * 1024 + (size_t)(64 * kb) * 1024 + 32 * nb, 1024, (bf16*)(ws + WS_WOUT) + (size_t)l * 1024 * 1024 + (size_t)(32 * nb) * 1024 + 64 * kb, 1024, scr, F.lane); }
         }
         for (int i = blockIdx.x * 512 + F.tid; i < 2 * 4 * 128 * 128; i += F.G * 512) {
             const int jj = i & 127, ii = (i >> 7) & 127, lg = i >> 14;
-            ((bf16*)(ws + WS_SGUW))[i] = (bf16)f2bf(jj <= ii ? args.in[I_SGUW][i] : 0.f);
-            ((bf16*)(ws + WS_PWT))[i] = (bf16)f2bf(args.in[I_POOLW][(size_t)lg * 16384 + jj * 128 + ii]);
-        }
-        for (int i = blockIdx.x * 512 + F.tid; i < 2 * 16 * 1024; i += F.G * 512) { const int l = i >> 14, r = (i >> 10) & 15, k = i & 1023; ((bf16*)(ws + WS_WLRB))[i] = (bf16)f2bf(args.in[I_WIN][(size_t)l * 1024 * D_IN + (size_t)k * D_IN + 5632 + r]); }
-        for (int i = blockIdx.x * 512 + F.tid; i < 2 * 16 * 1024; i += F.G * 512) { const int l = i >> 14, r = (i >> 10) & 15, k = i & 1023; wlr_all[i] = args.in[I_WIN][(size_t)l * 1024 * D_IN + (size_t)k * D_IN + 5632 + r]; }
+            ((bf16*)(ws + WS_SGUW))[i] = (bf16)f2bf(jj <= ii ? ka->in[I_SGUW][i] : 0.f);
+            ((bf16*)(ws + WS_PWT))[i] = (bf16)f2bf(ka->in[I_POOLW][(size_t)lg * 16384 + jj * 128 + ii]);
+        }
+        for (int i = blockIdx.x * 512 + F.tid; i < 2 * 16 * 1024; i += F.G * 512) { const int l = i >> 14, r = (i >> 10) & 15, k = i & 1023; ((bf16*)(ws + WS_WLRB))[i] = (bf16)f2bf(ka->in[I_WIN][(size_t)l * 1024 * D_IN + (size_t)k * D_IN + 5632 + r]); }
+        for (int i = blockIdx.x * 512 + F.tid; i < 2 * 16 * 1024; i += F.G * 512) { const int l = i >> 14, r = (i >> 10) & 15, k = i & 1023; wlr_all[i] = ka->in[I_WIN][(size_t)l * 1024 * D_IN + (size_t)k * D_IN + 5632 + r]; }
         __syncthreads();
         LAS float* sc = (LAS float*)F.lds;
         LAS float* part = (LAS float*)(F.lds + 65536);
-        for (int it = F.vcu; it < 2 * 48; it += F.G) {
-            const int l = it / 48, j0 = (it % 48) * 64;
-            for (int i = F.tid; i < 16 * 1024; i += 512) { const int bi = i >> 10, k = i & 1023; const float cv = bi < 8 ? args.in[I_CP][bi * 1024 + k] : args.in[I_CS][(bi - 8) * 1024 + k]; sc[i] = siluf_(cv); }
+        for (int i = F.tid; i < 16 * 1024; i += 512) { const int bi = i >> 10, k = i & 1023; const float cv = bi < 8 ? ka->in[I_CP][bi * 1024 + k] : ka->in[I_CS][(bi - 8) * 1024 + k]; sc[i] = siluf_(cv); }
+        __syncthreads();
+        for (int it = (F.vcu + 64) % F.G; it < 2 * 96; it += F.G) {
+            const int l = it / 96, j0 = (it % 96) * 32, col = F.tid & 31, ks = F.tid >> 5;
+            float a[16];
+#pragma unroll
+            for (int b = 0; b < 16; ++b) a[b] = 0.f;
+            const float* wp = ka->in[I_ADAW] + (size_t)l * 1024 * 3072 + j0 + col;
+#pragma unroll 16
+            for (int k = ks * 64; k < ks * 64 + 64; ++k) {
+                const float w = wp[(size_t)k * 3072];
+#pragma unroll
+                for (int b = 0; b < 16; ++b) a[b] += sc[b * 1024 + k] * w;
+            }
+#pragma unroll
+            for (int b = 0; b < 16; ++b) part[(ks * 16 + b) * 32 + col] = a[b];
             __syncthreads();
-            float a[16];
-#pragma unroll
-            for (int b = 0; b < 16; ++b) a[b] = 0.f;
-            const float* wp = args.in[I_ADAW] + (size_t)l * 1024 * 3072 + j0 + F.lane;
-            for (int k = F.wave * 128; k < F.wave * 128 + 128; ++k) {
-                const float w = wp[(size_t)k * 3072];
-#pragma unroll
-                for (int b = 0; b < 16; ++b) a[b] += sc[b * 1024 + k] * w;
-            }
-#pragma unroll
-            for (int b = 0; b < 16; ++b) part[(F.wave * 16 + b) * 64 + F.lane] = a[b];
+            { const int b = F.tid >> 5, j = F.tid & 31; float s = 0.f;
+#pragma unroll
+                for (int w = 0; w < 16; ++w) s += part[(w * 16 + b) * 32 + j];
+                mod_all[((size_t)l * 16 + b) * 3072 + j0 + j] = s + ka->in[I_ADAB][l * 3072 + j0 + j]; }
             __syncthreads();
-            for (int i = F.tid; i < 16 * 64; i += 512) { const int b = i >> 6, j = i & 63; float s = 0.f;
-#pragma unroll
-                for (int w = 0; w < 8; ++w) s += part[(w * 16 + b) * 64 + j];
-                mod_all[((size_t)l * 16 + b) * 3072 + j0 + j] = s + args.in[I_ADAB][l * 3072 + j0 + j]; }
-            __syncthreads();
         }
         GRID_BAR();
     }
-    if (KON(1) && IN(1)) {
+    if (KON(1) && IN(1)) for (int rep_ = 0; rep_ < REPS(1); ++rep_) {
         PHASE_BEGIN();
-        for (int m = gw; m < MT; m += NGW) {
-            const float* xrow = m < MP ? args.in[I_XP] + (size_t)m * DM : args.in[I_XS] + (size_t)(m - MP) * DM;
-            xn_row(xrow, args.in[I_PREG], mod_all + (size_t)batch_of_row(m) * 3072, XN + (size_t)m * DM, F.lane);
+        for (int m = 2 * gw; m < MT; m += 2 * NGW) {
+            const float* xrow = m < MP ? ka->in[I_XP] + (size_t)m * DM : ka->in[I_XS] + (size_t)(m - MP) * DM;
+            xn_rows2(xrow, ka->in[I_PREG], mod_all + (size_t)batch_of_row(m) * 3072, XN + (size_t)m * DM, F.lane);
         }
         GRID_BAR();
     }
@@ -518,7 +539,7 @@
             __syncthreads();
             pg8::Gemm g{XN, W1, 1024, 1024, 1024}; pg8::StaticOrder S; S.init(MT / 256, N1A / 256, F.G, (int)blockIdx.x);
             pg8::EpiZ E{Z, ZP, dout + O_PP + (size_t)l * NB * 15 * 512, dout + O_PS + (size_t)l * NB * 15 * 512};
-            pg8::gemm_phase<pg8::EpiZ, pg8::StaticOrder, true>(F.lds, g, S, E);
+            for (int rep_ = 0; rep_ < REPS(2); ++rep_) pg8::gemm_phase<pg8::EpiZ, pg8::StaticOrder, true>(F.lds, g, S, E);
             GRID_BAR();
         }
         if (KON(3) && IN(pb + 1)) {
@@ -535,7 +556,7 @@
                         const int ri = i >> 4, p = i & 15, t = t0 - 15 + ri; f32x4 v0 = {0.f, 0.f, 0.f, 0.f}, v1 = v0;
                         if (t >= 0) { const v4u raw = *(const GAS v4u*)(Z + (size_t)(m0 - 15 + ri) * ZP + CA + g * 128 + 8 * p);
                             v0 = (f32x4){pg8::bflo(raw.x), pg8::bfhi(raw.x), pg8::bflo(raw.y), pg8::bfhi(raw.y)}; v1 = (f32x4){pg8::bflo(raw.z), pg8::bfhi(raw.z), pg8::bflo(raw.w), pg8::bfhi(raw.w)}; }
-                        else if (smp) { const float* sp = args.in[I_SPOOL] + (((size_t)l * NB + bb) * 15 + (15 + t)) * 512 + g * 128 + 8 * p; v0 = *(const f32x4*)sp; v1 = *(const f32x4*)(sp + 4); }
+                        else if (smp) { const float* sp = ka->in[I_SPOOL] + (((size_t)l * NB + bb) * 15 + (15 + t)) * 512 + g * 128 + 8 * p; v0 = *(const f32x4*)sp; v1 = *(const f32x4*)(sp + 4); }
                         *(LAS f32x4*)(at + ri * 128 + 8 * p) = v0; *(LAS f32x4*)(at + ri * 128 + 8 * p + 4) = v1;
                     }
                     __syncthreads();
@@ -561,15 +582,17 @@
                         pg8::bf16x8 pwf[4];
 #pragma unroll
                         for (int s2 = 0; s2 < 4; ++s2) pwf[s2] = *(const GAS pg8::bf16x8*)(pwt + 32 * s2);
-                        const f32x4 ps = *(const f32x4*)(args.in[I_POOLS] + l * 512 + g * 128 + 16 * ctw + 4 * fq);
+                        const f32x4 ps = *(const f32x4*)(ka->in[I_POOLS] + l * 512 + g * 128 + 16 * ctw + 4 * fq);
+                        v2u graw[4];
+#pragma unroll
+                        for (int rt = 0; rt < 4; ++rt) graw[rt] = *(const GAS v2u*)(Z + (size_t)(m0 + 16 * rt + fr) * ZP + CGA + g * 128 + 16 * ctw + 4 * fq);
 #pragma unroll
                         for (int rt = 0; rt < 4; ++rt) {
                             pg8::f32x4 acc = {0.f, 0.f, 0.f, 0.f};
 #pragma unroll
                             for (int s2 = 0; s2 < 4; ++s2) { const pg8::bf16x8 df = *(const LAS pg8::bf16x8*)(DT + (16 * rt + fr) * 272 + (32 * s2 + 8 * fq) * 2); acc = __builtin_amdgcn_mfma_f32_16x16x32_bf16(pwf[s2], df, acc, 0, 0, 0); }
                             bf16* p = Z + (size_t)(m0 + 16 * rt + fr) * ZP + CGA + g * 128 + 16 * ctw + 4 * fq;
-                            const v2u graw = *(const GAS v2u*)p;
-                            v2u o; o.x = pk2(acc[0] * ps.x * siluf_(pg8::bflo(graw.x)), acc[1] * ps.y * siluf_(pg8::bfhi(graw.x))); o.y = pk2(acc[2] * ps.z * siluf_(pg8::bflo(graw.y)), acc[3] * ps.w * siluf_(pg8::bfhi(graw.y)));
+                            v2u o; o.x = pk2(acc[0] * ps.x * siluf_(pg8::bflo(graw[rt].x)), acc[1] * ps.y * siluf_(pg8::bfhi(graw[rt].x))); o.y = pk2(acc[2] * ps.z * siluf_(pg8::bflo(graw[rt].y)), acc[3] * ps.w * siluf_(pg8::bfhi(graw[rt].y)));
                             *(GAS v2u*)p = o;
                         }
                     }
@@ -580,27 +603,35 @@
                 LAS unsigned char* VN = F.lds;
                 LAS unsigned char* WT = F.lds + 128 * 272;
                 const int fr = F.lane & 15, fq = F.lane >> 4;
-                for (int it = F.vcu; it < 136 * 4; it += F.G) {
+                for (int it = (F.vcu + 224) % F.G; it < 136 * 4; it += F.G) {
                     const int ch = it >> 2, g = it & 3;
                     const bool smp = ch >= 128; const int L = smp ? 64 : 128, m0 = smp ? MP + (ch - 128) * 64 : ch * 128;
                     for (int i = F.tid; i < 2048; i += 512) { const int row = i >> 4, p = i & 15;
                         *(LAS v4u*)(WT + row * 272 + p * 16) = *(const GAS v4u*)((const bf16*)(ws + WS_SGUW) + ((size_t)(l * 4 + g) * 128 + row) * 128 + 8 * p); }
-                    for (int j = F.wave; j < L; j += 8) {
-                        const v4u raw = *(const GAS v4u*)(Z + (size_t)(m0 + j) * ZP + CVB + 8 * F.lane);
-                        float x[8]; x[0] = pg8::bflo(raw.x); x[1] = pg8::bfhi(raw.x); x[2] = pg8::bflo(raw.y); x[3] = pg8::bfhi(raw.y); x[4] = pg8::bflo(raw.z); x[5] = pg8::bfhi(raw.z); x[6] = pg8::bflo(raw.w); x[7] = pg8::bfhi(raw.w);
-                        float s = 0.f;
-#pragma unroll
-                        for (int e = 0; e < 8; ++e) s += x[e];
-                        const float mu = wave_sum(s) * (1.f / 512.f); float q = 0.f;
-#pragma unroll
-                        for (int e = 0; e < 8; ++e) { x[e] -= mu; q += x[e] * x[e]; }
-                        const float rstd = 1.0f / sqrtf(wave_sum(q) * (1.f / 512.f) + EPS);
-                        if ((F.lane >> 4) == g) {
-                            const int c0 = 8 * (F.lane & 15);
-                            const f32x4 g0 = *(const f32x4*)(args.in[I_SGUG] + l * 512 + g * 128 + c0), g1 = *(const f32x4*)(args.in[I_SGUG] + l * 512 + g * 128 + c0 + 4);
-                            const f32x4 y0 = (f32x4){x[0], x[1], x[2], x[3]} * rstd * g0, y1 = (f32x4){x[4], x[5], x[6], x[7]} * rstd * g1;
-                            *(LAS v4u*)(VN + j * 272 + c0 * 2) = (v4u){pk2(y0.x, y0.y), pk2(y0.z, y0.w), pk2(y1.x, y1.y), pk2(y1.z, y1.w)};
-                            if (smp) { float* dp = dout + O_SV + (((size_t)l * NB + (ch - 128)) * 64 + j) * 512 + g * 128 + c0; *(f32x4*)dp = y0; *(f32x4*)(dp + 4) = y1; }
+                    {
+                        const int c0 = 8 * (F.lane & 15);
+                        const f32x4 g0 = *(const f32x4*)(ka->in[I_SGUG] + l * 512 + g * 128 + c0), g1 = *(const f32x4*)(ka->in[I_SGUG] + l * 512 + g * 128 + c0 + 4);
+                        for (int r0 = 0; 8 * r0 < L; r0 += 4) {
+                            v4u rawv[4];
+#pragma unroll
+                            for (int r = 0; r < 4; ++r) rawv[r] = *(const GAS v4u*)(Z + (size_t)(m0 + F.wave + 8 * (r0 + r)) * ZP + CVB + 8 * F.lane);
+#pragma unroll
+                            for (int r = 0; r < 4; ++r) {
+                                const int j = F.wave + 8 * (r0 + r); const v4u raw = rawv[r];
+                                float x[8]; x[0] = pg8::bflo(raw.x); x[1] = pg8::bfhi(raw.x); x[2] = pg8::bflo(raw.y); x[3] = pg8::bfhi(raw.y); x[4] = pg8::bflo(raw.z); x[5] = pg8::bfhi(raw.z); x[6] = pg8::bflo(raw.w); x[7] = pg8::bfhi(raw.w);
+                                float s = 0.f;
+#pragma unroll
+                                for (int e = 0; e < 8; ++e) s += x[e];
+                                const float mu = wave_sum(s) * (1.f / 512.f); float q = 0.f;
+#pragma unroll
+                                for (int e = 0; e < 8; ++e) { x[e] -= mu; q += x[e] * x[e]; }
+                                const float rstd = 1.0f / sqrtf(wave_sum(q) * (1.f / 512.f) + EPS);
+                                if ((F.lane >> 4) == g) {
+                                    const f32x4 y0 = (f32x4){x[0], x[1], x[2], x[3]} * rstd * g0, y1 = (f32x4){x[4], x[5], x[6], x[7]} * rstd * g1;
+                                    *(LAS v4u*)(VN + j * 272 + c0 * 2) = (v4u){pk2(y0.x, y0.y), pk2(y0.z, y0.w), pk2(y1.x, y1.y), pk2(y1.z, y1.w)};
+                                    if (smp) { float* dp = dout + O_SV + (((size_t)l * NB + (ch - 128)) * 64 + j) * 512 + g * 128 + c0; *(f32x4*)dp = y0; *(f32x4*)(dp + 4) = y1; }
+                                }
+                            }
                         }
                     }
                     __syncthreads();
@@ -617,18 +648,21 @@
                                 vfr[s2] = (pg8::bf16x8){lo[0], lo[1], lo[2], lo[3], hi[0], hi[1], hi[2], hi[3]};
                             } else vfr[s2] = (pg8::bf16x8){0, 0, 0, 0, 0, 0, 0, 0};
                         }
+                        const size_t rb0 = (size_t)(m0 + fr) * ZP + g * 128 + 16 * ctw + 4 * fq;
+                        const float* bp = ka->in[I_SGUB] + (l * 4 + g) * 128 + fr;
+                        v2u uc = *(const GAS v2u*)(Z + rb0 + CU), gc = *(const GAS v2u*)(Z + rb0 + CGB); float bc = bp[0];
 #pragma unroll
                         for (int rt = 0; rt < 8; ++rt) {
                             if (16 * rt < L) {
+                                v2u un = uc, gn = gc; float bn = bc;
+                                if (16 * (rt + 1) < L) { const size_t rbn = rb0 + (size_t)(16 * (rt + 1)) * ZP; un = *(const GAS v2u*)(Z + rbn + CU); gn = *(const GAS v2u*)(Z + rbn + CGB); bn = bp[16 * (rt + 1)]; }
                                 pg8::f32x4 acc = {0.f, 0.f, 0.f, 0.f};
 #pragma unroll
                                 for (int s2 = 0; s2 < 4; ++s2) if (s2 <= (rt >> 1)) { const pg8::bf16x8 wf = *(const LAS pg8::bf16x8*)(WT + (16 * rt + fr) * 272 + (32 * s2 + 8 * fq) * 2); acc = __builtin_amdgcn_mfma_f32_16x16x32_bf16(vfr[s2], wf, acc, 0, 0, 0); }
-                                const int i = 16 * rt + fr; const float bias = args.in[I_SGUB][(l * 4 + g) * 128 + i];
-                                const size_t rb = (size_t)(m0 + i) * ZP + g * 128 + 16 * ctw + 4 * fq;
-                                const v2u uraw = *(const GAS v2u*)(Z + rb + CU), graw = *(const GAS v2u*)(Z + rb + CGB);
-                                v2u o; o.x = pk2(pg8::bflo(uraw.x) * (acc[0] + bias) * siluf_(pg8::bflo(graw.x)), pg8::bfhi(uraw.x) * (acc[1] + bias) * siluf_(pg8::bfhi(graw.x)));
-                                o.y = pk2(pg8::bflo(uraw.y) * (acc[2] + bias) * siluf_(pg8::bflo(graw.y)), pg8::bfhi(uraw.y) * (acc[3] + bias) * siluf_(pg8::bfhi(graw.y)));
-                                *(GAS v2u*)(Z + rb + CGB) = o;
+                                v2u o; o.x = pk2(pg8::bflo(uc.x) * (acc[0] + bc) * siluf_(pg8::bflo(gc.x)), pg8::bfhi(uc.x) * (acc[1] + bc) * siluf_(pg8::bfhi(gc.x)));
+                                o.y = pk2(pg8::bflo(uc.y) * (acc[2] + bc) * siluf_(pg8::bflo(gc.y)), pg8::bfhi(uc.y) * (acc[3] + bc) * siluf_(pg8::bfhi(gc.y)));
+                                *(GAS v2u*)(Z + rb0 + (size_t)(16 * rt) * ZP + CGB) = o;
+                                uc = un; gc = gn; bc = bn;
                             }
                         }
                     }
@@ -641,13 +675,13 @@
                 LAS unsigned char* KT = F.lds + 64 * PQ;
                 LAS float* tot = (LAS float*)(F.lds + 2 * 64 * PQ);
                 const int d = F.tid & 127, tg = __builtin_amdgcn_readfirstlane(F.tid >> 7);
-                for (int it = F.vcu; it < 1056; it += F.G) {
+                for (int it = (F.vcu + 192) % F.G; it < 1056; it += F.G) {
                     const bool smp = it >= 1024; const int bh = smp ? it - 1024 : it >> 5, c = smp ? 0 : it & 31, bb = bh >> 2, h = bh & 3;
                     const int mb = (smp ? MP + bb * 64 : bb * SEQ) + c * 64;
                     float w2[16];
 #pragma unroll
-                    for (int r = 0; r < 16; ++r) w2[r] = args.in[I_WA2][(size_t)l * 16 * 512 + r * 512 + h * 128 + d];
-                    const float bad = args.in[I_BA][l * 512 + h * 128 + d];
+                    for (int r = 0; r < 16; ++r) w2[r] = ka->in[I_WA2][(size_t)l * 16 * 512 + r * 512 + h * 128 + d];
+                    const float bad = ka->in[I_BA][l * 512 + h * 128 + d];
                     float bl[16], qv[16], kv[16]; float run = 0.f;
 #pragma unroll
                     for (int i = 0; i < 16; ++i) {
@@ -723,7 +757,7 @@
                 pg8::f32x4 accS[2];
                 float* sout = dout + (smp ? O_GS : O_GP) + (((size_t)l * NB + bb) * 4 + h) * 128 * 256 + 32 * sl + 16 * ct + fr;
                 if (smp) {
-                    const float* s0 = args.in[I_SGLA] + (((size_t)l * NB + bb) * 4 + h) * 128 * 256 + 32 * sl + 16 * ct + fr;
+                    const float* s0 = ka->in[I_SGLA] + (((size_t)l * NB + bb) * 4 + h) * 128 * 256 + 32 * sl + 16 * ct + fr;
 #pragma unroll
                     for (int k2 = 0; k2 < 2; ++k2)
 #pragma unroll
@@ -811,19 +845,19 @@
         }
         if (KON(4) && IN(pb + 3)) {
         PHASE_BEGIN();
-            for (int m = gw; m < MT; m += NGW) {
-                v2u raw[4], graw[4]; float ss[4];
-#pragma unroll
-                for (int h = 0; h < 4; ++h) { raw[h] = *(const GAS v2u*)(Z + (size_t)m * ZP + CVC + h * 256 + 4 * F.lane); graw[h] = *(const GAS v2u*)(Z + (size_t)m * ZP + CGC + h * 256 + 4 * F.lane); }
-                const f32x4 gg = *(const f32x4*)(args.in[I_GLAG] + l * 256 + 4 * F.lane);
-#pragma unroll
-                for (int h = 0; h < 4; ++h) { const float o0 = pg8::bflo(raw[h].x), o1 = pg8::bfhi(raw[h].x), o2 = pg8::bflo(raw[h].y), o3 = pg8::bfhi(raw[h].y); ss[h] = wave_sum((o0 * o0 + o1 * o1) + (o2 * o2 + o3 * o3)); }
-#pragma unroll
-                for (int h = 0; h < 4; ++h) {
-                    const float rstd = 1.0f / sqrtf(ss[h] * (1.f / 256.f) + EPS);
-                    v2u w; w.x = pk2(pg8::bflo(raw[h].x) * rstd * gg.x * siluf_(pg8::bflo(graw[h].x)), pg8::bfhi(raw[h].x) * rstd * gg.y * siluf_(pg8::bfhi(graw[h].x)));
-                    w.y = pk2(pg8::bflo(raw[h].y) * rstd * gg.z * siluf_(pg8::bflo(graw[h].y)), pg8::bfhi(raw[h].y) * rstd * gg.w * siluf_(pg8::bfhi(graw[h].y)));
-                    *(GAS v2u*)(Z + (size_t)m * ZP + CVC + h * 256 + 4 * F.lane) = w;
+            for (int m = 2 * gw; m < MT; m += 2 * NGW) {
+                v2u raw[8], graw[8]; float ss[8];
+#pragma unroll
+                for (int q = 0; q < 8; ++q) { const size_t rb = (size_t)(m + (q >> 2)) * ZP + (q & 3) * 256 + 4 * F.lane; raw[q] = *(const GAS v2u*)(Z + rb + CVC); graw[q] = *(const GAS v2u*)(Z + rb + CGC); }
+                const f32x4 gg = *(const f32x4*)(ka->in[I_GLAG] + l * 256 + 4 * F.lane);
+#pragma unroll
+                for (int q = 0; q < 8; ++q) { const float o0 = pg8::bflo(raw[q].x), o1 = pg8::bfhi(raw[q].x), o2 = pg8::bflo(raw[q].y), o3 = pg8::bfhi(raw[q].y); ss[q] = wave_sum((o0 * o0 + o1 * o1) + (o2 * o2 + o3 * o3)); }
+#pragma unroll
+                for (int q = 0; q < 8; ++q) {
+                    const float rstd = 1.0f / sqrtf(ss[q] * (1.f / 256.f) + EPS);
+                    v2u w; w.x = pk2(pg8::bflo(raw[q].x) * rstd * gg.x * siluf_(pg8::bflo(graw[q].x)), pg8::bfhi(raw[q].x) * rstd * gg.y * siluf_(pg8::bfhi(graw[q].x)));
+                    w.y = pk2(pg8::bflo(raw[q].y) * rstd * gg.z * siluf_(pg8::bflo(graw[q].y)), pg8::bfhi(raw[q].y) * rstd * gg.w * siluf_(pg8::bfhi(graw[q].y)));
+                    *(GAS v2u*)(Z + (size_t)(m + (q >> 2)) * ZP + CVC + (q & 3) * 256 + 4 * F.lane) = w;
                 }
             }
             GRID_BAR();
@@ -832,52 +866,65 @@
         PHASE_BEGIN();
             pg8::Gemm g{XN, W1 + (size_t)N1A * 1024, 1024, 1024, 1024}; pg8::StaticOrder S; S.init(MT / 256, N1B / 256, F.G, (int)blockIdx.x);
             pg8::EpiGm E{Z, ZP};
-            pg8::gemm_phase<pg8::EpiGm, pg8::StaticOrder, true>(F.lds, g, S, E);
+            for (int rep_ = 0; rep_ < REPS(5); ++rep_) pg8::gemm_phase<pg8::EpiGm, pg8::StaticOrder, true>(F.lds, g, S, E);
             GRID_BAR();
         }
         if (KON(6) && IN(pb + 5)) {
         PHASE_BEGIN();
             pg8::Gemm g{Z + CY, (const bf16*)(ws + WS_WCAT) + (size_t)l * 1024 * 2048, ZP, 2048, 2048}; pg8::StaticOrder S; S.init(MT / 256, 4, F.G, (int)blockIdx.x);
             pg8::EpiMerge E{Z, ZP, XN, 1024};
-            pg8::gemm_phase<pg8::EpiMerge, pg8::StaticOrder, true>(F.lds, g, S, E);
+            for (int rep_ = 0; rep_ < REPS(6); ++rep_) pg8::gemm_phase<pg8::EpiMerge, pg8::StaticOrder, true>(F.lds, g, S, E);
             GRID_BAR();
         }
         if (KON(7) && IN(pb + 6)) {
         PHASE_BEGIN();
             pg8::Gemm g{XN, (const bf16*)(ws + WS_WOUT) + (size_t)l * 1024 * 1024, 1024, 1024, 1024}; pg8::StaticOrder S; S.init(MT / 256, 4, F.G, (int)blockIdx.x);
             pg8::EpiF32 E{OUTF, 1024};
-            pg8::gemm_phase<pg8::EpiF32, pg8::StaticOrder, true>(F.lds, g, S, E);
+            for (int rep_ = 0; rep_ < REPS(7); ++rep_) pg8::gemm_phase<pg8::EpiF32, pg8::StaticOrder, true>(F.lds, g, S, E);
             GRID_BAR();
         }
         if (KON(8) && IN(pb + 7)) {
         PHASE_BEGIN();
-            for (int m = gw; m < MT; m += NGW) {
-                const float* xprev = (l == 0) ? (m < MP ? args.in[I_XP] + (size_t)m * DM : args.in[I_XS] + (size_t)(m - MP) * DM) : dout + (size_t)m * DM;
-                const GAS f32x4* orow = (const GAS f32x4*)(OUTF + (size_t)m * DM) + F.lane;
+            for (int m = 2 * gw; m < MT; m += 2 * NGW) {
+                const float* xprev = (l == 0) ? (m < MP ? ka->in[I_XP] + (size_t)m * DM : ka->in[I_XS] + (size_t)(m - MP) * DM) : dout + (size_t)m * DM;
                 const float* modb = mod_l + (size_t)batch_of_row(m) * 3072;
-                f32x4 v[4]; float s = 0.f;
-#pragma unroll
-                for (int j = 0; j < 4; ++j) { v[j] = orow[64 * j]; s += (v[j].x * v[j].x + v[j].y * v[j].y) + (v[j].z * v[j].z + v[j].w * v[j].w); }
-                const float rstd = 1.0f / sqrtf(wave_sum(s) * (1.f / DM) + EPS);
-                float s2 = 0.f;
+                f32x4 v[2][4], xp[2][4]; float s[2];
+#pragma unroll
+                for (int r = 0; r < 2; ++r)
+#pragma unroll
+                    for (int j = 0; j < 4; ++j) { v[r][j] = ((const GAS f32x4*)(OUTF + (size_t)(m + r) * DM) + F.lane)[64 * j]; xp[r][j] = ((const GAS f32x4*)(xprev + (size_t)r * DM) + F.lane)[64 * j]; }
+#pragma unroll
+                for (int r = 0; r < 2; ++r) { float a = 0.f;
+#pragma unroll
+                    for (int j = 0; j < 4; ++j) a += (v[r][j].x * v[r][j].x + v[r][j].y * v[r][j].y) + (v[r][j].z * v[r][j].z + v[r][j].w * v[r][j].w);
+                    s[r] = a; }
+                s[0] = wave_sum(s[0]); s[1] = wave_sum(s[1]);
+                float s2[2] = {0.f, 0.f};
 #pragma unroll
                 for (int j = 0; j < 4; ++j) {
                     const int c = 4 * F.lane + 256 * j;
-                    const f32x4 pg = *(const f32x4*)(args.in[I_POSTG] + l * 1024 + c), gt = *(const f32x4*)(modb + 2048 + c), xp = *(const f32x4*)(xprev + c);
-                    v[j] = xp + gt * ((v[j] * rstd) * pg);
-                    *(f32x4*)(dout + (size_t)m * DM + c) = v[j];
-                    s2 += (v[j].x * v[j].x + v[j].y * v[j].y) + (v[j].z * v[j].z + v[j].w * v[j].w);
+                    const f32x4 pg = *(const f32x4*)(ka->in[I_POSTG] + l * 1024 + c), gt = *(const f32x4*)(modb + 2048 + c);
+#pragma unroll
+                    for (int r = 0; r < 2; ++r) {
+                        const float rstd = 1.0f / sqrtf(s[r] * (1.f / DM) + EPS);
+                        v[r][j] = xp[r][j] + gt * ((v[r][j] * rstd) * pg);
+                        *(f32x4*)(dout + (size_t)(m + r) * DM + c) = v[r][j];
+                        s2[r] += (v[r][j].x * v[r][j].x + v[r][j].y * v[r][j].y) + (v[r][j].z * v[r][j].z + v[r][j].w * v[r][j].w);
+                    }
                 }
                 if (l + 1 < DEPTH) {
-                    const float rstd2 = 1.0f / sqrtf(wave_sum(s2) * (1.f / DM) + EPS);
+                    s2[0] = wave_sum(s2[0]); s2[1] = wave_sum(s2[1]);
                     const float* modn = mod_all + ((size_t)(l + 1) * 16 + batch_of_row(m)) * 3072;
-                    GAS unsigned long long* o8 = (GAS unsigned long long*)(XN + (size_t)m * DM) + F.lane;
 #pragma unroll
                     for (int j = 0; j < 4; ++j) {
                         const int c = 4 * F.lane + 256 * j;
-                        const f32x4 gg = *(const f32x4*)(args.in[I_PREG] + (l + 1) * 1024 + c), sh = *(const f32x4*)(modn + c), sc = *(const f32x4*)(modn + 1024 + c);
-                        const f32x4 hh = (v[j] * rstd2) * gg * (sc + 1.0f) + sh;
-                        o8[64 * j] = (unsigned long long)pk2(hh.x, hh.y) | ((unsigned long long)pk2(hh.z, hh.w) << 32);
+                        const f32x4 gg = *(const f32x4*)(ka->in[I_PREG] + (l + 1) * 1024 + c), sh = *(const f32x4*)(modn + c), sc = *(const f32x4*)(modn + 1024 + c);
+#pragma unroll
+                        for (int r = 0; r < 2; ++r) {
+                            const float rstd2 = 1.0f / sqrtf(s2[r] * (1.f / DM) + EPS);
+                            const f32x4 hh = (v[r][j] * rstd2) * gg * (sc + 1.0f) + sh;
+                            ((GAS unsigned long long*)(XN + (size_t)(m + r) * DM) + F.lane)[64 * j] = (unsigned long long)pk2(hh.x, hh.y) | ((unsigned long long)pk2(hh.z, hh.w) << 32);
+                        }
                     }
                 }
             }
@@ -886,6 +933,12 @@
     }
 #undef IN
 #undef GRID_BAR
+#undef mod_all
+#undef zlr
+#undef wlr_all
+#undef XN
+#undef Z
+#undef OUTF
 }
 
 extern "C" void kernel_launch(void* const* d_in, const int* in_sizes, int n_in, void* d_out, int out_size, void* d_ws, size_t ws_size, hipStream_t stream) {
@@ -906,6 +959,13 @@
     a.ph_lo = 0; a.ph_hi = NPH; a.li = 0;
     hipLaunchKernelGGL(mk_fwd, dim3(grid), dim3(NWAVES * 64), LDS_BYTES, stream, a);
 #else
-    for (int p = 0; p < NPH; ++p) { a.ph_lo = p; a.ph_hi = p + 1; a.li = p; hipLaunchKernelGGL(mk_fwd, dim3(grid), dim3(NWAVES * 64), LDS_BYTES, stream, a); }
+#ifndef DUP_LO
+#define DUP_LO 0
+#define DUP_HI 0
 #endif
-}
+    for (int p = 0; p < NPH; ++p) {
+        a.ph_lo = p; a.ph_hi = p + 1; a.li = p; hipLaunchKernelGGL(mk_fwd, dim3(grid), dim3(NWAVES * 64), LDS_BYTES, stream, a);
+        if (p + 1 == DUP_HI) for (int q = DUP_LO; q < DUP_HI; ++q) { a.ph_lo = q; a.ph_hi = q + 1; a.li = q; hipLaunchKernelGGL(mk_fwd, dim3(grid), dim3(NWAVES * 64), LDS_BYTES, stream, a); }
+    }
+#endif
+}
```

After: 1.684 ms. -5.7%, faster.
